# Performance work log

Measured on AMD Instinct MI355X. Metric: run time of the kernel, lower is better.

The kernel has to match this reference:

```python
"""One inference step of a hybrid diffusion / flow-matching trunk (DEPTH layers), two request groups, shared weights.

Each layer applies three sandwich-normed sub-layers. Each sub-layer is adaLN-modulated (shift, scale, gate taken from
SiLU(cond) @ w_mod[l] + b_mod[l]):
  1. half-step SwiGLU FFN (residual weight 1/2)
  2. parallel head-group token mixing
  3. half-step SwiGLU FFN (residual weight 1/2)
Token mixing uses one combined input projection whose columns feed four head groups (256 mixing channels each):
  A: bidirectional gated linear attention (GLA, chunked, 4 heads, low-rank data-dependent decay, per-direction gates)
  B: windowed grouped-query attention (+-128 tokens, 4 q / 2 kv heads, learned per-head sink logit, banded blocks)
  C: Fourier mixing: real part of the 2-D DFT over (positions, channels) in 4 channel groups of 64
  D: multi-head latent attention (low-rank q / kv compression, decoupled rotary key, 4 heads)
The group outputs are concatenated and passed through one output projection.

Group (i), context pass: x_prompt (BATCH, SEQ, D_MODEL), modulated by c_ctx (D_MODEL,); context reads only context.
Group (ii), denoising step: x_sample (DEC_BATCH, DEC_SEQ, D_MODEL), modulated by c (DEC_BATCH, D_MODEL). Latent tokens
  read latent tokens (per mixer pattern, 2-D axial rotary on the GRID_W-wide grid) plus the cached context tensors
  of PAST_LEN tokens.

Returns the tuple (y_prompt, y_sample, new_state_gla, new_swa_k, new_swa_v, new_mla_ckv, new_mla_krope):
  y_prompt       (BATCH, SEQ, D_MODEL)
  y_sample       (DEC_BATCH, DEC_SEQ, D_MODEL)
  new_state_gla  (BATCH, DEPTH, 2, GLA_HEADS, GLA_DK, GLA_DV)  final forward / backward context scan states
  new_swa_k      (BATCH, DEPTH, SEQ, SWA_KV_HEADS, HEAD_DIM)   context keys (no position)
  new_swa_v      (BATCH, DEPTH, SEQ, SWA_KV_HEADS, HEAD_DIM)   context values
  new_mla_ckv    (BATCH, DEPTH, SEQ, MLA_KV_RANK)              normalised compressed KV latent
  new_mla_krope  (BATCH, DEPTH, SEQ, MLA_ROPE)                 decoupled key (unrotated, context has no position)
The cache inputs state_gla, cache_swa_k, cache_swa_v, cache_mla_ckv and cache_mla_krope have the same layouts,
with leading dim DEC_BATCH and context length PAST_LEN.
"""
import jax, jax.numpy as jnp
from jax import lax
import numpy as np

D_MODEL = 1024
BATCH = 16
SEQ = 256
DEPTH = 4
DEC_BATCH = 4
DEC_SEQ = 4096
PAST_LEN = 256

GRID_W = 64
HEAD_DIM = 64
GLA_HEADS = 4
GLA_DK = 64
GLA_DV = 64
GLA_GATE_RANK = 16
GLA_TAU = 16.0
GLA_CHUNK = 64
SWA_Q_HEADS = 4
SWA_KV_HEADS = 2
SWA_REP = SWA_Q_HEADS // SWA_KV_HEADS
SWA_WINDOW = 128
SWA_BLOCK = 128
FNET_GROUPS = 4
FNET_GROUP_CH = 64
MLA_HEADS = 4
MLA_Q_RANK = 256
MLA_KV_RANK = 128
MLA_NOPE = 64
MLA_ROPE = 32
MLA_V = 64
D_FF = 2816
FFN_RES = 0.5
N_MOD = 9
ROPE_BASE = 10000.0
EPS = 1e-6
Q_BLOCK = 128
NEG_INF = -1e30

IN_SIZES = (
    GLA_HEADS * GLA_DK, GLA_HEADS * GLA_DK, GLA_HEADS * GLA_DV, GLA_HEADS * GLA_DV,
    GLA_GATE_RANK, GLA_GATE_RANK,
    SWA_Q_HEADS * HEAD_DIM, SWA_KV_HEADS * HEAD_DIM, SWA_KV_HEADS * HEAD_DIM,
    FNET_GROUPS * FNET_GROUP_CH,
    MLA_Q_RANK, MLA_KV_RANK, MLA_ROPE,
)
D_IN = sum(IN_SIZES)
MIX_WIDTH = GLA_HEADS * GLA_DV + SWA_Q_HEADS * HEAD_DIM + FNET_GROUPS * FNET_GROUP_CH + MLA_HEADS * MLA_V


def _rmsnorm(x, g):
    xf = x.astype(jnp.float32)
    y = xf * lax.rsqrt(jnp.mean(xf * xf, axis=-1, keepdims=True) + EPS)
    return (y * g.astype(jnp.float32)).astype(x.dtype)


def _split_cols(z):
    offs = np.cumsum(IN_SIZES)[:-1].tolist()
    return jnp.split(z, offs, axis=-1)


def _split_heads(z, n_heads):
    b, s, _ = z.shape
    return z.reshape(b, s, n_heads, -1).transpose(0, 2, 1, 3)


def _merge_heads(z):
    b, h, s, d = z.shape
    return z.transpose(0, 2, 1, 3).reshape(b, s, h * d)


def _rope_1d(x, pos):
    dim = x.shape[-1]
    inv = ROPE_BASE ** (-jnp.arange(0, dim, 2, dtype=jnp.float32) / dim)
    ang = pos[:, None] * inv[None, :]
    cos, sin = jnp.cos(ang), jnp.sin(ang)
    x1, x2 = jnp.split(x.astype(jnp.float32), 2, axis=-1)
    return jnp.concatenate([x1 * cos - x2 * sin, x2 * cos + x1 * sin], axis=-1).astype(x.dtype)


def _rope_axial(x):
    t = jnp.arange(x.shape[-2])
    rows = (t // GRID_W).astype(jnp.float32)
    cols = (t % GRID_W).astype(jnp.float32)
    half = x.shape[-1] // 2
    return jnp.concatenate([_rope_1d(x[..., :half], rows), _rope_1d(x[..., half:], cols)], axis=-1)


def _softmax_with_sink(s, sink):
    if sink is None:
        return jax.nn.softmax(s, axis=-1)
    sk = sink.astype(jnp.float32).reshape(sink.shape + (1,) * (s.ndim - 3))[None]
    m = jnp.maximum(jnp.max(s, axis=-1, keepdims=True), sk)
    e = jnp.exp(s - m)
    return e / (jnp.sum(e, axis=-1, keepdims=True) + jnp.exp(sk - m))


def _dense_attention(q, k, v, sink=None):
    """q [B,G,R,Sq,D], k [B,G,Sk,D], v [B,G,Sk,Dv]; swept over 128-query blocks."""
    b, g, r, sq, d = q.shape
    nq = sq // Q_BLOCK
    scale = d ** -0.5
    qb = jnp.moveaxis(q.reshape(b, g, r, nq, Q_BLOCK, d), 3, 0)

    def one_block(qblk):
        s = jnp.einsum("bgrqd,bgkd->bgrqk", qblk, k).astype(jnp.float32) * scale
        p = _softmax_with_sink(s, sink)
        return jnp.einsum("bgrqk,bgkd->bgrqd", p.astype(v.dtype), v)

    o = lax.map(one_block, qb)
    return jnp.moveaxis(o, 0, 3).reshape(b, g, r, sq, v.shape[-1])


def _window_attention(q, k, v, k_ctx, v_ctx, sink):
    """Banded +-SWA_WINDOW attention over latent keys plus all context keys, one softmax with sink.
    q [B,G,R,S,D]; k, v [B,G,S,D]; k_ctx, v_ctx [B,G,C,D]."""
    b, g, r, s, d = q.shape
    nb = s // SWA_BLOCK
    kw_len = 3 * SWA_BLOCK

    def bands(t):
        tb = jnp.pad(t, ((0, 0), (0, 0), (SWA_BLOCK, SWA_BLOCK), (0, 0))).reshape(b, g, nb + 2, SWA_BLOCK, t.shape[-1])
        return jnp.concatenate([tb[:, :, :-2], tb[:, :, 1:-1], tb[:, :, 2:]], axis=3)

    kw, vw = bands(k), bands(v)
    qb = q.reshape(b, g, r, nb, SWA_BLOCK, d)
    scale = d ** -0.5
    s_loc = jnp.einsum("bgrnqd,bgnkd->bgrnqk", qb, kw).astype(jnp.float32) * scale
    s_ctx = jnp.einsum("bgrnqd,bgcd->bgrnqc", qb, k_ctx).astype(jnp.float32) * scale
    qpos = jnp.arange(nb)[:, None, None] * SWA_BLOCK + jnp.arange(SWA_BLOCK)[None, :, None]
    kpos = jnp.arange(nb)[:, None, None] * SWA_BLOCK - SWA_BLOCK + jnp.arange(kw_len)[None, None, :]
    valid = (jnp.abs(qpos - kpos) <= SWA_WINDOW) & (kpos >= 0) & (kpos < s)
    s_loc = jnp.where(valid, s_loc, NEG_INF)
    p = _softmax_with_sink(jnp.concatenate([s_loc, s_ctx], axis=-1), sink).astype(v.dtype)
    o = (jnp.einsum("bgrnqk,bgnkd->bgrnqd", p[..., :kw_len], vw)
         + jnp.einsum("bgrnqc,bgcd->bgrnqd", p[..., kw_len:], v_ctx))
    return o.reshape(b, g, r, s, d)


def _gla_scan(q, k, v, log_a, s0):
    """Chunked gated linear attention. q,k,log_a [B,H,S,DK], v [B,H,S,DV], s0 [B,H,DK,DV].
    S_t = diag(a_t) S_{t-1} + k_t^T v_t,  o_t = q_t S_t."""
    b, h, s, _ = q.shape
    dv = v.shape[-1]
    n = s // GLA_CHUNK

    def chunks(t):
        return jnp.moveaxis(t.astype(jnp.float32).reshape(b, h, n, GLA_CHUNK, t.shape[-1]), 2, 0)

    causal = jnp.tril(jnp.ones((GLA_CHUNK, GLA_CHUNK), dtype=bool))

    def step(state, inp):
        qc, kc, vc, ac = inp
        cum = jnp.cumsum(ac, axis=-2)
        last = cum[..., -1:, :]
        q_dec = qc * jnp.exp(cum)
        k_inv = kc * jnp.exp(-cum)
        att = jnp.where(causal, jnp.einsum("bhid,bhjd->bhij", q_dec, k_inv), 0.0)
        o = jnp.einsum("bhij,bhjv->bhiv", att, vc) + jnp.einsum("bhid,bhdv->bhiv", q_dec, state)
        state = (jnp.exp(last)[..., 0, :, None] * state
                 + jnp.einsum("bhjd,bhjv->bhdv", kc * jnp.exp(last - cum), vc))
        return state, o

    state, o = lax.scan(step, s0.astype(jnp.float32), (chunks(q), chunks(k), chunks(v), chunks(log_a)))
    return jnp.moveaxis(o, 0, 2).reshape(b, h, s, dv), state


def _gla_mixer(q, k, v, r, a_f, a_b, lp, s0_f, s0_b):
    qh = _split_heads(q, GLA_HEADS) * (GLA_DK ** -0.5)
    kh = _split_heads(k, GLA_HEADS)
    vh = _split_heads(v, GLA_HEADS)

    def log_decay(a, i):
        logit = (a @ lp["gla_w_gate"][i] + lp["gla_b_gate"][i]).astype(jnp.float32)
        return _split_heads(jax.nn.log_sigmoid(logit) / GLA_TAU, GLA_HEADS)

    def flip(t):
        return jnp.flip(t, axis=2)

    o_f, st_f = _gla_scan(qh, kh, vh, log_decay(a_f, 0), s0_f)
    o_b, st_b = _gla_scan(flip(qh), flip(kh), flip(vh), flip(log_decay(a_b, 1)), s0_b)
    o = _rmsnorm(o_f + flip(o_b), lp["gla_g_out"]).astype(r.dtype)
    return _merge_heads(o) * jax.nn.silu(r), st_f, st_b


def _fourier_mix(z):
    b, s, _ = z.shape
    zg = z.astype(jnp.float32).reshape(b, s, FNET_GROUPS, FNET_GROUP_CH)
    y = jnp.fft.fft2(zg, axes=(1, 3), norm="ortho").real
    return y.reshape(b, s, FNET_GROUPS * FNET_GROUP_CH).astype(z.dtype)


def _mla_expand(c_kv, w_kv_b):
    b, s, _ = c_kv.shape
    kv = (c_kv @ w_kv_b).reshape(b, s, MLA_HEADS, MLA_NOPE + MLA_V).transpose(0, 2, 1, 3)
    return kv[..., :MLA_NOPE], kv[..., MLA_NOPE:]


def _token_mix(h, lp, ctx):
    """h [B,S,D]. ctx None: context path (returns context tensors); else latent path reading cached context."""
    b, s, _ = h.shape
    latent = ctx is not None
    (q_g, k_g, v_g, r_g, a_f, a_b, q_s, k_s, v_s, z_f, q_a, kv_a, k_r) = _split_cols(h @ lp["w_in"])

    if latent:
        s0_f, s0_b = ctx["gla"][:, 0], ctx["gla"][:, 1]
    else:
        s0_f = jnp.zeros((b, GLA_HEADS, GLA_DK, GLA_DV), jnp.float32)
        s0_b = s0_f
    o_gla, st_f, st_b = _gla_mixer(q_g, k_g, v_g, r_g, a_f, a_b, lp, s0_f, s0_b)

    qs = _split_heads(q_s, SWA_Q_HEADS)
    ks = _split_heads(k_s, SWA_KV_HEADS)
    vs = _split_heads(v_s, SWA_KV_HEADS)
    sink = lp["swa_sink"].reshape(SWA_KV_HEADS, SWA_REP)
    if latent:
        qs = _rope_axial(qs).reshape(b, SWA_KV_HEADS, SWA_REP, s, HEAD_DIM)
        o_swa = _window_attention(qs, _rope_axial(ks), vs, ctx["swa_k"], ctx["swa_v"], sink)
    else:
        o_swa = _dense_attention(qs.reshape(b, SWA_KV_HEADS, SWA_REP, s, HEAD_DIM), ks, vs, sink)
    o_swa = _merge_heads(o_swa.reshape(b, SWA_Q_HEADS, s, HEAD_DIM))

    o_fft = _fourier_mix(z_f)

    c_kv = _rmsnorm(kv_a, lp["mla_g_kv"])
    q_m = (_rmsnorm(q_a, lp["mla_g_q"]) @ lp["mla_w_q_b"]).reshape(b, s, MLA_HEADS, MLA_NOPE + MLA_ROPE).transpose(0, 2, 1, 3)
    k_nope, v_m = _mla_expand(c_kv, lp["mla_w_kv_b"])
    k_rope = k_r[:, None]
    if latent:
        q_m = jnp.concatenate([q_m[..., :MLA_NOPE], _rope_axial(q_m[..., MLA_NOPE:])], axis=-1)
        k_rope = _rope_axial(k_rope)
    k_m = jnp.concatenate([k_nope, jnp.broadcast_to(k_rope, (b, MLA_HEADS, s, MLA_ROPE))], axis=-1)
    if latent:
        c_len = ctx["mla_ckv"].shape[1]
        kc_nope, v_c = _mla_expand(ctx["mla_ckv"], lp["mla_w_kv_b"])
        k_c = jnp.concatenate([kc_nope, jnp.broadcast_to(ctx["mla_kr"][:, None], (b, MLA_HEADS, c_len, MLA_ROPE))], axis=-1)
        k_m = jnp.concatenate([k_c, k_m], axis=2)
        v_m = jnp.concatenate([v_c, v_m], axis=2)
    o_mla = _merge_heads(_dense_attention(q_m[:, :, None], k_m, v_m)[:, :, 0])

    out = jnp.concatenate([o_gla, o_swa, o_fft, o_mla], axis=-1) @ lp["w_out"]
    if latent:
        return out, None
    new_ctx = (jnp.stack([st_f, st_b], axis=1),
               k_s.reshape(b, s, SWA_KV_HEADS, HEAD_DIM),
               v_s.reshape(b, s, SWA_KV_HEADS, HEAD_DIM),
               c_kv, k_r)
    return out, new_ctx


def _swiglu(h, lp, i):
    return (jax.nn.silu(h @ lp["ffn_gate"][i]) * (h @ lp["ffn_up"][i])) @ lp["ffn_down"][i]


def _layer(x, mod, lp, ctx):
    """x [B,S,D]; mod [B or 1, 9*D] = (shift, scale, gate) x (ffn1, mix, ffn2)."""
    sh1, sc1, gt1, sh2, sc2, gt2, sh3, sc3, gt3 = jnp.split(mod[:, None, :].astype(x.dtype), N_MOD, axis=-1)
    g = lp["g_norm"]
    h = _rmsnorm(x, g[0]) * (1 + sc1) + sh1
    x = x + FFN_RES * gt1 * _rmsnorm(_swiglu(h, lp, 0), g[1])
    h = _rmsnorm(x, g[2]) * (1 + sc2) + sh2
    o, new_ctx = _token_mix(h, lp, ctx)
    x = x + gt2 * _rmsnorm(o, g[3])
    h = _rmsnorm(x, g[4]) * (1 + sc3) + sh3
    x = x + FFN_RES * gt3 * _rmsnorm(_swiglu(h, lp, 1), g[5])
    return x, new_ctx


def setup_inputs(seed: int = 0) -> dict:
    key = jax.random.key(seed)
    ks = jax.random.split(key, 26)
    D = D_MODEL

    def nrm(k, shape, scale):
        return jax.random.normal(k, shape, jnp.float32) * scale

    return {
        "x_prompt": nrm(ks[0], (BATCH, SEQ, D), 1.0),
        "x_sample": nrm(ks[1], (DEC_BATCH, DEC_SEQ, D), 1.0),
        "c": nrm(ks[2], (DEC_BATCH, D), 1.0),
        "state_gla": nrm(ks[3], (DEC_BATCH, DEPTH, 2, GLA_HEADS, GLA_DK, GLA_DV), 1.0),
        "cache_swa_k": nrm(ks[4], (DEC_BATCH, DEPTH, PAST_LEN, SWA_KV_HEADS, HEAD_DIM), 1.0),
        "cache_swa_v": nrm(ks[5], (DEC_BATCH, DEPTH, PAST_LEN, SWA_KV_HEADS, HEAD_DIM), 1.0),
        "cache_mla_ckv": nrm(ks[6], (DEC_BATCH, DEPTH, PAST_LEN, MLA_KV_RANK), 1.0),
        "cache_mla_krope": nrm(ks[7], (DEC_BATCH, DEPTH, PAST_LEN, MLA_ROPE), 1.0),
        "c_ctx": nrm(ks[8], (D,), 1.0),
        "w_mod": nrm(ks[9], (DEPTH, D, N_MOD * D), 0.5 * D ** -0.5),
        "b_mod": nrm(ks[10], (DEPTH, N_MOD * D), 0.02),
        "g_norm": 1.0 + nrm(ks[11], (DEPTH, 6, D), 0.02),
        "w_ffn_gate": nrm(ks[12], (DEPTH, 2, D, D_FF), D ** -0.5),
        "w_ffn_up": nrm(ks[13], (DEPTH, 2, D, D_FF), D ** -0.5),
        "w_ffn_down": nrm(ks[14], (DEPTH, 2, D_FF, D), D_FF ** -0.5),
        "w_in": nrm(ks[15], (DEPTH, D, D_IN), D ** -0.5),
        "gla_w_gate": nrm(ks[16], (DEPTH, 2, GLA_GATE_RANK, GLA_HEADS * GLA_DK), GLA_GATE_RANK ** -0.5),
        "gla_b_gate": nrm(ks[17], (DEPTH, 2, GLA_HEADS * GLA_DK), 0.1),
        "gla_g_out": 1.0 + nrm(ks[18], (DEPTH, GLA_DV), 0.02),
        "swa_sink": nrm(ks[19], (DEPTH, SWA_Q_HEADS), 0.1),
        "mla_g_q": 1.0 + nrm(ks[20], (DEPTH, MLA_Q_RANK), 0.02),
        "mla_g_kv": 1.0 + nrm(ks[21], (DEPTH, MLA_KV_RANK), 0.02),
        "mla_w_q_b": nrm(ks[22], (DEPTH, MLA_Q_RANK, MLA_HEADS * (MLA_NOPE + MLA_ROPE)), MLA_Q_RANK ** -0.5),
        "mla_w_kv_b": nrm(ks[23], (DEPTH, MLA_KV_RANK, MLA_HEADS * (MLA_NOPE + MLA_V)), MLA_KV_RANK ** -0.5),
        "w_out": nrm(ks[24], (DEPTH, MIX_WIDTH, D), MIX_WIDTH ** -0.5),
    }


def reference(x_prompt, x_sample, c, state_gla, cache_swa_k, cache_swa_v, cache_mla_ckv, cache_mla_krope,
              c_ctx, w_mod, b_mod, g_norm, w_ffn_gate, w_ffn_up, w_ffn_down, w_in, gla_w_gate, gla_b_gate,
              gla_g_out, swa_sink, mla_g_q, mla_g_kv, mla_w_q_b, mla_w_kv_b, w_out):
    y_prompt, y_sample = x_prompt, x_sample
    st_gla, st_k, st_v, st_ckv, st_kr = [], [], [], [], []
    for l in range(DEPTH):
        lp = {
            "w_in": w_in[l], "w_out": w_out[l], "g_norm": g_norm[l],
            "ffn_gate": w_ffn_gate[l], "ffn_up": w_ffn_up[l], "ffn_down": w_ffn_down[l],
            "gla_w_gate": gla_w_gate[l], "gla_b_gate": gla_b_gate[l], "gla_g_out": gla_g_out[l],
            "swa_sink": swa_sink[l], "mla_g_q": mla_g_q[l], "mla_g_kv": mla_g_kv[l],
            "mla_w_q_b": mla_w_q_b[l], "mla_w_kv_b": mla_w_kv_b[l],
        }
        mod_ctx = jax.nn.silu(c_ctx)[None, :] @ w_mod[l] + b_mod[l]
        mod_lat = jax.nn.silu(c) @ w_mod[l] + b_mod[l]

        y_prompt, (g_st, k_c, v_c, ckv_c, kr_c) = _layer(y_prompt, mod_ctx, lp, None)
        st_gla.append(g_st)
        st_k.append(k_c)
        st_v.append(v_c)
        st_ckv.append(ckv_c)
        st_kr.append(kr_c)

        ctx = {
            "gla": state_gla[:, l],
            "swa_k": cache_swa_k[:, l].transpose(0, 2, 1, 3),
            "swa_v": cache_swa_v[:, l].transpose(0, 2, 1, 3),
            "mla_ckv": cache_mla_ckv[:, l],
            "mla_kr": cache_mla_krope[:, l],
        }
        y_sample, _ = _layer(y_sample, mod_lat, lp, ctx)

    return (y_prompt, y_sample, jnp.stack(st_gla, axis=1), jnp.stack(st_k, axis=1), jnp.stack(st_v, axis=1),
            jnp.stack(st_ckv, axis=1), jnp.stack(st_kr, axis=1))
```

## Files before the change

### kernel.hip

```cpp
#include <hip/hip_runtime.h>
#include <hip/hip_cooperative_groups.h>
#include <cstdio>
#include <cstdint>
namespace cg = cooperative_groups;

#ifndef MULTI_LAUNCH
#define MULTI_LAUNCH 0
#endif

#define DI __device__ __forceinline__
typedef unsigned short bf16_t;
typedef short bf16x8 __attribute__((ext_vector_type(8)));
typedef short bf16x4 __attribute__((ext_vector_type(4)));
typedef float f32x16 __attribute__((ext_vector_type(16)));
typedef unsigned u32x4 __attribute__((ext_vector_type(4)));
typedef unsigned u32x2 __attribute__((ext_vector_type(2)));
#define MFMA32(a, b, c) __builtin_amdgcn_mfma_f32_32x32x16_bf16((a), (b), (c), 0, 0, 0)

constexpr int NT = 256, NW = NT / 64;
constexpr int DM = 1024, M_CTX = 4096, M_LAT = 16384, M_TOT = 20480, M_EXT = 21504;
constexpr int DFF = 2816, DIN = 2240;
constexpr float EPS = 1e-6f;
constexpr int SMEM_BYTES = 60 * 1024;
constexpr int PITCH = 72;
constexpr int ZQG = 0, ZKG = 256, ZVG = 512, ZRG = 768, ZAF = 1024, ZQS = 1056, ZKS = 1312, ZVS = 1440, ZF = 1568, ZQA = 1824, ZKVA = 2080, ZKR = 2208;
constexpr size_t O_YP = 0, O_YS = 4194304, O_ST = 20971520, O_SK = 23068672, O_SV = 25165824, O_CKV = 27262976, O_KR = 29360128;

struct Params {
  const float *x_prompt, *x_sample, *c, *state_gla, *cache_swa_k, *cache_swa_v, *cache_mla_ckv, *cache_mla_krope, *c_ctx,
      *w_mod, *b_mod, *g_norm, *w_gate, *w_up, *w_down, *w_in, *gla_w_gate, *gla_b_gate, *gla_g_out, *swa_sink, *mla_g_q,
      *mla_g_kv, *w_qb, *w_kvb, *w_out;
  float* out;
  float *X, *F, *MOD, *ROPE_S, *ROPE_M, *GLA_B, *GLA_DL;
  bf16_t *H, *TWL, *TWC, *WGU, *WD, *WIN, *WOUT, *WQB, *WKVB, *ACT, *Z, *QS, *KS, *VS, *CKV, *QLAT, *KR, *QM, *KV, *ABTL,
      *ABTC, *GLA_S, *MIX;
};

constexpr size_t al256(size_t x) { return (x + 255) & ~(size_t)255; }
constexpr size_t OFF_X = 0;
constexpr size_t OFF_H = OFF_X + al256((size_t)M_TOT * DM * 4);
constexpr size_t OFF_MOD = OFF_H + al256((size_t)M_TOT * DM * 2);
constexpr size_t OFF_ROPE_S = OFF_MOD + al256((size_t)4 * 5 * 9216 * 4);
constexpr size_t OFF_ROPE_M = OFF_ROPE_S + al256(64 * 16 * 2 * 4);
constexpr size_t OFF_TWL = OFF_ROPE_M + al256(64 * 8 * 2 * 4);
constexpr size_t OFF_TWC = OFF_TWL + al256((size_t)4096 * 8192 * 2);
constexpr size_t OFF_WGU = OFF_TWC + al256((size_t)256 * 512 * 2);
constexpr size_t OFF_WD = OFF_WGU + al256((size_t)2 * 5632 * 1024 * 2);
constexpr size_t OFF_WIN = OFF_WD + al256((size_t)2 * 1024 * DFF * 2);
constexpr size_t OFF_WOUT = OFF_WIN + al256((size_t)2304 * 1024 * 2);
constexpr size_t OFF_WQB = OFF_WOUT + al256((size_t)1024 * 1024 * 2);
constexpr size_t OFF_WKVB = OFF_WQB + al256((size_t)384 * 256 * 2);
constexpr size_t OFF_Z = OFF_WKVB + al256((size_t)512 * 128 * 2);
constexpr size_t OFF_QS = OFF_Z + al256((size_t)M_TOT * DIN * 2);
constexpr size_t OFF_KS = OFF_QS + al256((size_t)M_TOT * 256 * 2);
constexpr size_t OFF_VS = OFF_KS + al256((size_t)M_EXT * 128 * 2);
constexpr size_t OFF_CKV = OFF_VS + al256((size_t)M_EXT * 128 * 2);
constexpr size_t OFF_QLAT = OFF_CKV + al256((size_t)M_EXT * 128 * 2);
constexpr size_t OFF_KR = OFF_QLAT + al256((size_t)M_TOT * 256 * 2);
constexpr size_t OFF_QM = OFF_KR + al256((size_t)M_EXT * 32 * 2);
constexpr size_t OFF_KV = OFF_QM + al256((size_t)M_TOT * 384 * 2);
constexpr size_t OFF_ABTL = OFF_KV + al256((size_t)M_EXT * 512 * 2);
constexpr size_t OFF_ABTC = OFF_ABTL + al256((size_t)4 * 256 * 8192 * 2);
constexpr size_t OFF_GLA_B = OFF_ABTC + al256((size_t)16 * 256 * 512 * 2);
constexpr size_t OFF_GLA_DL = OFF_GLA_B + al256((size_t)2560 * 4096 * 4);
constexpr size_t OFF_GLA_S = OFF_GLA_DL + al256((size_t)2560 * 64 * 4);
constexpr size_t OFF_MIX = OFF_GLA_S + al256((size_t)2560 * 4096 * 2);
constexpr size_t OFF_BAR = OFF_MIX + al256((size_t)M_TOT * 1024 * 2);
constexpr size_t OFF_END0 = OFF_BAR + al256(16384);
constexpr size_t OFF_ACTEND = OFF_QS + al256((size_t)M_TOT * DFF * 2);
constexpr size_t WS_NEED = OFF_END0 > OFF_ACTEND ? OFF_END0 : OFF_ACTEND;
struct PArg { const float* in[25]; float* out; unsigned char* ws; };
#define GAS __attribute__((address_space(1)))
struct PArgG { GAS const float* in[25]; GAS float* out; GAS unsigned char* ws; };
DI Params make_params(const PArg& a0) {
  const PArgG& a = *(const PArgG*)&a0;
  Params p;
  p.x_prompt = (const float*)a.in[0];
  p.x_sample = (const float*)a.in[1];
  p.c = (const float*)a.in[2];
  p.state_gla = (const float*)a.in[3];
  p.cache_swa_k = (const float*)a.in[4];
  p.cache_swa_v = (const float*)a.in[5];
  p.cache_mla_ckv = (const float*)a.in[6];
  p.cache_mla_krope = (const float*)a.in[7];
  p.c_ctx = (const float*)a.in[8];
  p.w_mod = (const float*)a.in[9];
  p.b_mod = (const float*)a.in[10];
  p.g_norm = (const float*)a.in[11];
  p.w_gate = (const float*)a.in[12];
  p.w_up = (const float*)a.in[13];
  p.w_down = (const float*)a.in[14];
  p.w_in = (const float*)a.in[15];
  p.gla_w_gate = (const float*)a.in[16];
  p.gla_b_gate = (const float*)a.in[17];
  p.gla_g_out = (const float*)a.in[18];
  p.swa_sink = (const float*)a.in[19];
  p.mla_g_q = (const float*)a.in[20];
  p.mla_g_kv = (const float*)a.in[21];
  p.w_qb = (const float*)a.in[22];
  p.w_kvb = (const float*)a.in[23];
  p.w_out = (const float*)a.in[24];
  p.out = (float*)a.out;
  p.X = (float*)(GAS float*)(a.ws + OFF_X);
  p.H = (bf16_t*)(GAS bf16_t*)(a.ws + OFF_H);
  p.MOD = (float*)(GAS float*)(a.ws + OFF_MOD);
  p.ROPE_S = (float*)(GAS float*)(a.ws + OFF_ROPE_S);
  p.ROPE_M = (float*)(GAS float*)(a.ws + OFF_ROPE_M);
  p.TWL = (bf16_t*)(GAS bf16_t*)(a.ws + OFF_TWL);
  p.TWC = (bf16_t*)(GAS bf16_t*)(a.ws + OFF_TWC);
  p.WGU = (bf16_t*)(GAS bf16_t*)(a.ws + OFF_WGU);
  p.WD = (bf16_t*)(GAS bf16_t*)(a.ws + OFF_WD);
  p.WIN = (bf16_t*)(GAS bf16_t*)(a.ws + OFF_WIN);
  p.WOUT = (bf16_t*)(GAS bf16_t*)(a.ws + OFF_WOUT);
  p.WQB = (bf16_t*)(GAS bf16_t*)(a.ws + OFF_WQB);
  p.WKVB = (bf16_t*)(GAS bf16_t*)(a.ws + OFF_WKVB);
  p.Z = (bf16_t*)(GAS bf16_t*)(a.ws + OFF_Z);
  p.QS = (bf16_t*)(GAS bf16_t*)(a.ws + OFF_QS);
  p.KS = (bf16_t*)(GAS bf16_t*)(a.ws + OFF_KS);
  p.VS = (bf16_t*)(GAS bf16_t*)(a.ws + OFF_VS);
  p.CKV = (bf16_t*)(GAS bf16_t*)(a.ws + OFF_CKV);
  p.QLAT = (bf16_t*)(GAS bf16_t*)(a.ws + OFF_QLAT);
  p.KR = (bf16_t*)(GAS bf16_t*)(a.ws + OFF_KR);
  p.QM = (bf16_t*)(GAS bf16_t*)(a.ws + OFF_QM);
  p.KV = (bf16_t*)(GAS bf16_t*)(a.ws + OFF_KV);
  p.ABTL = (bf16_t*)(GAS bf16_t*)(a.ws + OFF_ABTL);
  p.ABTC = (bf16_t*)(GAS bf16_t*)(a.ws + OFF_ABTC);
  p.GLA_B = (float*)(GAS float*)(a.ws + OFF_GLA_B);
  p.GLA_DL = (float*)(GAS float*)(a.ws + OFF_GLA_DL);
  p.GLA_S = (bf16_t*)(GAS bf16_t*)(a.ws + OFF_GLA_S);
  p.MIX = (bf16_t*)(GAS bf16_t*)(a.ws + OFF_MIX);
  p.F = (float*)(GAS float*)(a.ws + OFF_Z);
  p.ACT = (bf16_t*)(GAS bf16_t*)(a.ws + OFF_QS);
  return p;
}

DI int ltid() { int t = __builtin_amdgcn_workitem_id_x(); asm volatile("" : "+v"(t)); return t; }
DI int lbid() { int t = __builtin_amdgcn_workgroup_id_x(); asm volatile("" : "+s"(t)); return t; }
DI bf16_t f2bf(float x) { unsigned u = __float_as_uint(x); u += 0x7fffu + ((u >> 16) & 1u); return (bf16_t)(u >> 16); }
DI float bf2f(bf16_t b) { return __uint_as_float(((unsigned)b) << 16); }
DI unsigned pack2(float a, float b) { return (unsigned)f2bf(a) | ((unsigned)f2bf(b) << 16); }
DI float wave_sum(float v) {
#pragma unroll
  for (int o = 32; o > 0; o >>= 1) v += __shfl_xor(v, o);
  return v;
}
DI float silu_f(float x) { return x / (1.f + __expf(-x)); }
DI int crow(int r, int h) { return (r & 3) + 8 * (r >> 2) + 4 * h; }


#define XB_TMO      128
#define XB_XCNT(j)  (256  + 64 * (j))
#define XB_XSUB(j)  (1280 + 64 * (j))
#define XB_XGEN(j)  (2304 + 64 * (j))
#define XB_TOP      3328
#define XB_TOPGEN   3392
#define XCD_BAR_WORDS 3456
#define XB_SPIN_CAP (1u << 22)
#define LAS __attribute__((address_space(3)))
DI unsigned xb_ld(unsigned* p) { return __hip_atomic_load(p, __ATOMIC_RELAXED, __HIP_MEMORY_SCOPE_AGENT); }
DI unsigned xb_add(unsigned* p, unsigned v) { return __hip_atomic_fetch_add(p, v, __ATOMIC_RELAXED, __HIP_MEMORY_SCOPE_AGENT); }
DI unsigned xb_xcc_id() { return (unsigned)__builtin_amdgcn_s_getreg((3 << 11) | 20) & 0xFu; }
#define XB_SPIN(cond, bar) do { unsigned _sp = 0; while (cond) { __builtin_amdgcn_s_sleep(1); \
    if ((++_sp & 255u) == 0u) { if (xb_ld(&(bar)[XB_TMO])) break; if (_sp > XB_SPIN_CAP) { atomicAdd(&(bar)[XB_TMO], 1u); break; } } } } while (0)
struct XcdBarrier { unsigned* bar; unsigned x; volatile LAS unsigned* st; };
DI XcdBarrier xcd_barrier_post(unsigned* bar, volatile LAS unsigned* st) {
  XcdBarrier b; b.bar = bar; b.x = xb_xcc_id(); b.st = st;
  if (threadIdx.x == 0) (void)xb_add(&bar[XB_XCNT(b.x)], 1u);
  return b;
}
DI void xcd_barrier_complete(unsigned* bar, unsigned x, unsigned& nloc, unsigned& nx) {
  const unsigned G = gridDim.x * gridDim.y * gridDim.z;
  unsigned sum, cnt, mine, sp = 0u;
  for (;;) {
    sum = 0u; cnt = 0u; mine = 0u;
#pragma unroll
    for (unsigned j = 0; j < 16; ++j) { const unsigned c = xb_ld(&bar[XB_XCNT(j)]); sum += c; cnt += (c > 0u) ? 1u : 0u; mine = (j == x) ? c : mine; }
    if (sum == G) break;
    __builtin_amdgcn_s_sleep(1);
    if ((++sp & 255u) == 0u) { if (xb_ld(&bar[XB_TMO])) break; if (sp > XB_SPIN_CAP) { atomicAdd(&bar[XB_TMO], 1u); break; } }
  }
  nloc = mine > 0u ? mine : 1u; nx = cnt > 0u ? cnt : 1u;
}
DI void xcd_barrier(const XcdBarrier& b) {
  asm volatile("s_waitcnt vmcnt(0)" ::: "memory");
  __syncthreads();
  if (threadIdx.x == 0) {
    unsigned* bar = b.bar;
    __builtin_amdgcn_s_waitcnt(0);
    unsigned nloc = b.st[0], nx = b.st[1];
    if (nloc == 0u) { xcd_barrier_complete(bar, b.x, nloc, nx); b.st[0] = nloc; b.st[1] = nx; }
    const unsigned old = xb_add(&bar[XB_XSUB(b.x)], 1u);
    const unsigned gen = old / nloc;
    if (old + 1u == (gen + 1u) * nloc) {
      __builtin_amdgcn_fence(__ATOMIC_RELEASE, "agent");
      asm volatile("s_waitcnt vmcnt(0)" ::: "memory");
      const unsigned og = xb_add(&bar[XB_TOP], 1u);
      const unsigned tg = og / nx;
      if (og + 1u == (tg + 1u) * nx) xb_add(&bar[XB_TOPGEN], 1u);
      else XB_SPIN(xb_ld(&bar[XB_TOPGEN]) == tg, bar);
      __builtin_amdgcn_fence(__ATOMIC_ACQUIRE, "agent");
      xb_add(&bar[XB_XGEN(b.x)], 1u);
      asm volatile("s_waitcnt vmcnt(0)" ::: "memory");
    } else {
      XB_SPIN(xb_ld(&bar[XB_XGEN(b.x)]) == gen, bar);
      __builtin_amdgcn_fence(__ATOMIC_ACQUIRE, "agent");
      asm volatile("s_waitcnt vmcnt(0)" ::: "memory");
    }
  }
  __syncthreads();
}

template <class Epi>
DI void gemm_tile(const bf16_t* __restrict__ A, int lda, const bf16_t* __restrict__ Bt, int ldb, int K, int m0, int n0,
                  unsigned char* smem, const Epi& epi) {
  bf16_t* sA = (bf16_t*)smem;
  bf16_t* sB = sA + 128 * PITCH;
  const int tid = ltid(), lane = tid & 63, wid = tid >> 6, wm = wid >> 1, wn = wid & 1, l31 = lane & 31, h = lane >> 5;
  f32x16 acc[2][2];
#pragma unroll
  for (int a = 0; a < 2; ++a)
#pragma unroll
    for (int b = 0; b < 2; ++b)
#pragma unroll
      for (int i = 0; i < 16; ++i) acc[a][b][i] = 0.f;
  const int lrow = tid >> 3, lkc = tid & 7;
  u32x4 ra0, ra1, ra2, ra3, rb0, rb1, rb2, rb3, qa0, qa1, qa2, qa3, qb0, qb1, qb2, qb3;
  const bf16_t* Ap = A + (size_t)(m0 + lrow) * lda + lkc * 8;
  const bf16_t* Bp = Bt + (size_t)(n0 + lrow) * ldb + lkc * 8;
  const size_t sa32 = (size_t)32 * lda, sb32 = (size_t)32 * ldb;
#define GLOADP(kk) { const bf16_t* a2 = Ap + (kk); const bf16_t* b2 = Bp + (kk); \
    ra0 = *(const u32x4*)(a2); ra1 = *(const u32x4*)(a2 + sa32); ra2 = *(const u32x4*)(a2 + 2 * sa32); ra3 = *(const u32x4*)(a2 + 3 * sa32); \
    rb0 = *(const u32x4*)(b2); rb1 = *(const u32x4*)(b2 + sb32); rb2 = *(const u32x4*)(b2 + 2 * sb32); rb3 = *(const u32x4*)(b2 + 3 * sb32); }
#define GLOADQ(kk) { const bf16_t* a2 = Ap + (kk); const bf16_t* b2 = Bp + (kk); \
    qa0 = *(const u32x4*)(a2); qa1 = *(const u32x4*)(a2 + sa32); qa2 = *(const u32x4*)(a2 + 2 * sa32); qa3 = *(const u32x4*)(a2 + 3 * sa32); \
    qb0 = *(const u32x4*)(b2); qb1 = *(const u32x4*)(b2 + sb32); qb2 = *(const u32x4*)(b2 + 2 * sb32); qb3 = *(const u32x4*)(b2 + 3 * sb32); }
#define GCOMPUTE() _Pragma("unroll") for (int ks = 0; ks < 4; ++ks) { \
      bf16x8 af0 = *(const bf16x8*)(sA + (wm * 64 + l31) * PITCH + ks * 16 + h * 8); \
      bf16x8 af1 = *(const bf16x8*)(sA + (wm * 64 + 32 + l31) * PITCH + ks * 16 + h * 8); \
      bf16x8 bf0 = *(const bf16x8*)(sB + (wn * 64 + l31) * PITCH + ks * 16 + h * 8); \
      bf16x8 bf1 = *(const bf16x8*)(sB + (wn * 64 + 32 + l31) * PITCH + ks * 16 + h * 8); \
      acc[0][0] = MFMA32(bf0, af0, acc[0][0]); acc[0][1] = MFMA32(bf0, af1, acc[0][1]); \
      acc[1][0] = MFMA32(bf1, af0, acc[1][0]); acc[1][1] = MFMA32(bf1, af1, acc[1][1]); }
  bf16_t* wA = sA + lrow * PITCH + lkc * 8;
  bf16_t* wB = sB + lrow * PITCH + lkc * 8;
  GLOADP(0);
  GLOADQ(64);
  for (int k0 = 0; k0 < K; k0 += 128) {
    __syncthreads();
    *(u32x4*)(wA) = ra0; *(u32x4*)(wA + 32 * PITCH) = ra1; *(u32x4*)(wA + 64 * PITCH) = ra2; *(u32x4*)(wA + 96 * PITCH) = ra3;
    *(u32x4*)(wB) = rb0; *(u32x4*)(wB + 32 * PITCH) = rb1; *(u32x4*)(wB + 64 * PITCH) = rb2; *(u32x4*)(wB + 96 * PITCH) = rb3;
    __syncthreads();
    { const int kn = (k0 + 128 < K) ? k0 + 128 : k0; GLOADP(kn); }
    GCOMPUTE();
    __syncthreads();
    *(u32x4*)(wA) = qa0; *(u32x4*)(wA + 32 * PITCH) = qa1; *(u32x4*)(wA + 64 * PITCH) = qa2; *(u32x4*)(wA + 96 * PITCH) = qa3;
    *(u32x4*)(wB) = qb0; *(u32x4*)(wB + 32 * PITCH) = qb1; *(u32x4*)(wB + 64 * PITCH) = qb2; *(u32x4*)(wB + 96 * PITCH) = qb3;
    __syncthreads();
    { const int kn = (k0 + 192 < K) ? k0 + 192 : k0 + 64; GLOADQ(kn); }
    GCOMPUTE();
  }
#undef GLOADP
#undef GLOADQ
#undef GCOMPUTE
  epi(acc, m0 + wm * 64, n0 + wn * 64, l31, h);
}

struct EpiF32 {
  float* C; int ldc;
  DI void operator()(const f32x16 (&acc)[2][2], int mb0, int nb0, int l31, int h) const {
#pragma unroll
    for (int nb = 0; nb < 2; ++nb)
#pragma unroll
      for (int mb = 0; mb < 2; ++mb) {
        float* row = C + (size_t)(mb0 + mb * 32 + l31) * ldc + nb0 + nb * 32 + 4 * h;
#pragma unroll
        for (int g = 0; g < 4; ++g)
          *(float4*)(row + 8 * g) = make_float4(acc[nb][mb][4 * g], acc[nb][mb][4 * g + 1], acc[nb][mb][4 * g + 2], acc[nb][mb][4 * g + 3]);
      }
  }
};
struct EpiBf16 {
  bf16_t* C; int ldc; float scale; int ncols;
  DI void operator()(const f32x16 (&acc)[2][2], int mb0, int nb0, int l31, int h) const {
#pragma unroll
    for (int nb = 0; nb < 2; ++nb)
#pragma unroll
      for (int mb = 0; mb < 2; ++mb) {
        const int col0 = nb0 + nb * 32 + 4 * h;
        bf16_t* row = C + (size_t)(mb0 + mb * 32 + l31) * ldc + col0;
#pragma unroll
        for (int g = 0; g < 4; ++g) {
          if (col0 + 8 * g < ncols) {
            uint2 w;
            w.x = pack2(acc[nb][mb][4 * g] * scale, acc[nb][mb][4 * g + 1] * scale);
            w.y = pack2(acc[nb][mb][4 * g + 2] * scale, acc[nb][mb][4 * g + 3] * scale);
            *(uint2*)(row + 8 * g) = w;
          }
        }
      }
  }
};
struct EpiGateUp {
  bf16_t* C;
  DI void operator()(const f32x16 (&acc)[2][2], int mb0, int nb0, int l31, int h) const {
#pragma unroll
    for (int mb = 0; mb < 2; ++mb) {
      bf16_t* row = C + (size_t)(mb0 + mb * 32 + l31) * DFF + (nb0 >> 1) + 4 * h;
#pragma unroll
      for (int g = 0; g < 4; ++g) {
        float v[4];
#pragma unroll
        for (int i = 0; i < 4; ++i) v[i] = silu_f(acc[0][mb][4 * g + i]) * acc[1][mb][4 * g + i];
        uint2 w; w.x = pack2(v[0], v[1]); w.y = pack2(v[2], v[3]);
        *(uint2*)(row + 8 * g) = w;
      }
    }
  }
};
struct EpiWin {
  bf16_t* Z; float* out; int l;
  DI void operator()(const f32x16 (&acc)[2][2], int mb0, int nb0, int l31, int h) const {
#pragma unroll
    for (int nb = 0; nb < 2; ++nb)
#pragma unroll
      for (int mb = 0; mb < 2; ++mb) {
        const int m = mb0 + mb * 32 + l31;
        const int col0 = nb0 + nb * 32 + 4 * h;
        bf16_t* row = Z + (size_t)m * DIN + col0;
#pragma unroll
        for (int g = 0; g < 4; ++g) {
          const int col = col0 + 8 * g;
          if (col < DIN) {
            uint2 w;
            w.x = pack2(acc[nb][mb][4 * g], acc[nb][mb][4 * g + 1]);
            w.y = pack2(acc[nb][mb][4 * g + 2], acc[nb][mb][4 * g + 3]);
            *(uint2*)(row + 8 * g) = w;
            if (m < M_CTX) {
              const int b = m >> 8, s = m & 255;
              const size_t tok = (size_t)((b * 4 + l) * 256 + s);
              float* dst = nullptr;
              if (col >= ZKS && col < ZVS) dst = out + O_SK + tok * 128 + (col - ZKS);
              else if (col >= ZVS && col < ZF) dst = out + O_SV + tok * 128 + (col - ZVS);
              else if (col >= ZKR) dst = out + O_KR + tok * 32 + (col - ZKR);
              if (dst) *(float4*)dst = make_float4(acc[nb][mb][4 * g], acc[nb][mb][4 * g + 1], acc[nb][mb][4 * g + 2], acc[nb][mb][4 * g + 3]);
            }
          }
        }
      }
  }
};
struct EpiQm {
  bf16_t* C; const float* rope_m;
  DI void operator()(const f32x16 (&acc)[2][2], int mb0, int nb0, int l31, int h) const {
#pragma unroll
    for (int nb = 0; nb < 2; ++nb) {
      const int cb = nb0 + nb * 32;
      const bool isrope = ((cb >> 5) % 3) == 2;
#pragma unroll
      for (int mb = 0; mb < 2; ++mb) {
        const int m = mb0 + mb * 32 + l31;
        float v[16];
#pragma unroll
        for (int i = 0; i < 16; ++i) v[i] = acc[nb][mb][i];
        if (isrope && m >= M_CTX) {
          const int t = (m - M_CTX) & 4095;
          const int prow = t >> 6, pcol = t & 63;
#pragma unroll
          for (int half = 0; half < 2; ++half) {
            const int pos = half ? pcol : prow;
#pragma unroll
            for (int i = 0; i < 4; ++i) {
              const int j = 4 * h + i;
              const float cs = rope_m[(pos * 8 + j) * 2], sn = rope_m[(pos * 8 + j) * 2 + 1];
              const float x1 = v[8 * half + i], x2 = v[8 * half + 4 + i];
              v[8 * half + i] = x1 * cs - x2 * sn;
              v[8 * half + 4 + i] = x2 * cs + x1 * sn;
            }
          }
        }
        bf16_t* row = C + (size_t)m * 384 + cb + 4 * h;
#pragma unroll
        for (int g = 0; g < 4; ++g) {
          uint2 w; w.x = pack2(v[4 * g], v[4 * g + 1]); w.y = pack2(v[4 * g + 2], v[4 * g + 3]);
          *(uint2*)(row + 8 * g) = w;
        }
      }
    }
  }
};

DI void mod_item(const Params& p, int it, unsigned char* smem) {
  float* sc = (float*)smem;
  float* red = sc + 5 * 1024;
  const int tid = ltid(), lane = tid & 63, wid = tid >> 6;
  const int l = it / 144, n = (it % 144) * 64 + lane;
  __syncthreads();
  for (int e = tid; e < 5 * 1024; e += NT) {
    const int i = e >> 10, k = e & 1023;
    const float v = i == 0 ? p.c_ctx[k] : p.c[(i - 1) * 1024 + k];
    sc[e] = v / (1.f + expf(-v));
  }
  __syncthreads();
  float a0 = 0, a1 = 0, a2 = 0, a3 = 0, a4 = 0;
  const float* w = p.w_mod + ((size_t)l * 1024 + wid * 256) * 9216 + n;
#pragma unroll 8
  for (int k = 0; k < 256; ++k) {
    const float wv = w[(size_t)k * 9216];
    const int kk = wid * 256 + k;
    a0 += sc[kk] * wv; a1 += sc[1024 + kk] * wv; a2 += sc[2048 + kk] * wv; a3 += sc[3072 + kk] * wv; a4 += sc[4096 + kk] * wv;
  }
  red[(wid * 5 + 0) * 64 + lane] = a0; red[(wid * 5 + 1) * 64 + lane] = a1; red[(wid * 5 + 2) * 64 + lane] = a2;
  red[(wid * 5 + 3) * 64 + lane] = a3; red[(wid * 5 + 4) * 64 + lane] = a4;
  __syncthreads();
  for (int e = tid; e < 320; e += NT) {
    const int i = e >> 6, cl = e & 63;
    float s = 0.f;
    for (int w4 = 0; w4 < 4; ++w4) s += red[(w4 * 5 + i) * 64 + cl];
    const int col = (it % 144) * 64 + cl;
    p.MOD[(size_t)(l * 5 + i) * 9216 + col] = s + p.b_mod[(size_t)l * 9216 + col];
  }
}

DI void phase_init(const Params& p, unsigned char* smem) {
  const int nb = gridDim.x, bid = lbid(), tid = ltid();
  for (int it = bid; it < 1602; it += nb) {
    if (it < 576) mod_item(p, it, smem);
    else if (it < 1600) {
      const int r0 = (it - 576) * 4;
      for (int e = tid; e < 4 * 1024; e += NT) {
        const int r = r0 + (e >> 10), k8 = (e & 1023) * 8;
        unsigned w[4];
#pragma unroll
        for (int j = 0; j < 4; ++j) {
          float v[2];
#pragma unroll
          for (int q = 0; q < 2; ++q) {
            const int k = k8 + 2 * j + q;
            const int idx = (r * (k & 4095)) & 4095;
            const float ang = (float)idx * (1.0f / 2048.0f);
            v[q] = k < 4096 ? cospif(ang) : -sinpif(ang);
          }
          w[j] = pack2(v[0], v[1]);
        }
        *(uint4*)(p.TWL + (size_t)r * 8192 + k8) = make_uint4(w[0], w[1], w[2], w[3]);
      }
    } else if (it == 1600) {
      for (int e = tid; e < 256 * 512; e += NT) {
        const int r = e >> 9, k = e & 511;
        const int idx = (r * (k & 255)) & 255;
        const float ang = (float)idx * (1.0f / 128.0f);
        p.TWC[e] = f2bf(k < 256 ? cospif(ang) : -sinpif(ang));
      }
    } else {
      for (int e = tid; e < 64 * 16; e += NT) {
        const int pos = e >> 4, j = e & 15;
        const float inv = powf(10000.0f, -(float)(2 * j) / 32.0f);
        const float ang = (float)pos * inv;
        p.ROPE_S[e * 2] = cosf(ang); p.ROPE_S[e * 2 + 1] = sinf(ang);
      }
      for (int e = tid; e < 64 * 8; e += NT) {
        const int pos = e >> 3, j = e & 7;
        const float inv = powf(10000.0f, -(float)(2 * j) / 16.0f);
        const float ang = (float)pos * inv;
        p.ROPE_M[e * 2] = cosf(ang); p.ROPE_M[e * 2 + 1] = sinf(ang);
      }
    }
  }
}

DI void conv_tile(const float* __restrict__ src, int N, bf16_t* __restrict__ dst, int K, int kt, int nt, int mode, unsigned char* smem) {
  float* ts = (float*)smem;
  const int tid = ltid();
  __syncthreads();
#pragma unroll
  for (int i = 0; i < 4; ++i) {
    const int r = (tid >> 4) + 16 * i, c4 = (tid & 15) * 4;
    const float4 v = *(const float4*)(src + (size_t)(kt * 64 + r) * N + nt * 64 + c4);
    ts[r * 65 + c4] = v.x; ts[r * 65 + c4 + 1] = v.y; ts[r * 65 + c4 + 2] = v.z; ts[r * 65 + c4 + 3] = v.w;
  }
  __syncthreads();
  const int nl = tid >> 2, ks = (tid & 3) * 16;
  const int n = nt * 64 + nl;
  int drow = n;
  if (mode == 1) drow = (n >> 5) * 64 + (n & 31);
  else if (mode == 2) drow = (n >> 5) * 64 + 32 + (n & 31);
  unsigned w[8];
#pragma unroll
  for (int j = 0; j < 8; ++j) w[j] = pack2(ts[(ks + 2 * j) * 65 + nl], ts[(ks + 2 * j + 1) * 65 + nl]);
  bf16_t* d = dst + (size_t)drow * K + kt * 64 + ks;
  *(uint4*)d = make_uint4(w[0], w[1], w[2], w[3]);
  *(uint4*)(d + 8) = make_uint4(w[4], w[5], w[6], w[7]);
}
DI void convert_layer(const Params& p, int l, unsigned char* smem) {
  for (int t = lbid(); t < 5080; t += gridDim.x) {
    if (t < 2816) {
      const int q = t / 704, r = t % 704, i = q >> 1, which = q & 1;
      const float* src = (which ? p.w_up : p.w_gate) + (size_t)(l * 2 + i) * 1024 * DFF;
      conv_tile(src, DFF, p.WGU + (size_t)i * 5632 * 1024, 1024, r / 44, r % 44, 1 + which, smem);
    } else if (t < 4224) {
      const int q = (t - 2816) / 704, r = (t - 2816) % 704;
      conv_tile(p.w_down + (size_t)(l * 2 + q) * DFF * 1024, 1024, p.WD + (size_t)q * 1024 * DFF, DFF, r / 16, r % 16, 0, smem);
    } else if (t < 4784) {
      const int r = t - 4224;
      conv_tile(p.w_in + (size_t)l * 1024 * DIN, DIN, p.WIN, 1024, r / 35, r % 35, 0, smem);
    } else if (t < 5040) {
      const int r = t - 4784;
      conv_tile(p.w_out + (size_t)l * 1024 * 1024, 1024, p.WOUT, 1024, r / 16, r % 16, 0, smem);
    } else if (t < 5064) {
      const int r = t - 5040;
      conv_tile(p.w_qb + (size_t)l * 256 * 384, 384, p.WQB, 256, r / 6, r % 6, 0, smem);
    } else {
      const int r = t - 5064;
      conv_tile(p.w_kvb + (size_t)l * 128 * 512, 512, p.WKVB, 128, r / 8, r % 8, 0, smem);
    }
  }
}

struct EwArgs {
  const float *xin_ctx, *xin_lat; float *xout_ctx, *xout_lat;
  const float* F; int lu, gate_idx, gpost_idx; float res_w;
  int do_norm, ln, sc_idx, sh_idx, gpre_idx;
};
DI void phase_ew(const Params& p, const EwArgs& a) {
  const int lane = ltid() & 63, gw = lbid() * NW + (ltid() >> 6), gs = gridDim.x * NW;
  for (int r = gw; r < M_TOT; r += gs) {
    const int mi = r < M_CTX ? 0 : 1 + ((r - M_CTX) >> 12);
    const float* xs = r < M_CTX ? a.xin_ctx + (size_t)r * DM : a.xin_lat + (size_t)(r - M_CTX) * DM;
    float4 x[4];
#pragma unroll
    for (int j = 0; j < 4; ++j) x[j] = *(const float4*)(xs + lane * 4 + 256 * j);
    if (a.F) {
      const float* fr = a.F + (size_t)r * DM;
      const float* gate = p.MOD + (size_t)(a.lu * 5 + mi) * 9216 + a.gate_idx * 1024;
      const float* gp = p.g_norm + (size_t)(a.lu * 6 + a.gpost_idx) * 1024;
      float4 f[4]; float ss = 0.f;
#pragma unroll
      for (int j = 0; j < 4; ++j) { f[j] = *(const float4*)(fr + lane * 4 + 256 * j); ss += f[j].x * f[j].x + f[j].y * f[j].y + f[j].z * f[j].z + f[j].w * f[j].w; }
      ss = wave_sum(ss);
      const float rs = rsqrtf(ss * (1.f / 1024.f) + EPS) * a.res_w;
      float* xo = r < M_CTX ? a.xout_ctx + (size_t)r * DM : a.xout_lat + (size_t)(r - M_CTX) * DM;
#pragma unroll
      for (int j = 0; j < 4; ++j) {
        const float4 g = *(const float4*)(gate + lane * 4 + 256 * j), q = *(const float4*)(gp + lane * 4 + 256 * j);
        x[j].x += g.x * (f[j].x * rs * q.x); x[j].y += g.y * (f[j].y * rs * q.y); x[j].z += g.z * (f[j].z * rs * q.z); x[j].w += g.w * (f[j].w * rs * q.w);
        *(float4*)(xo + lane * 4 + 256 * j) = x[j];
      }
    }
    if (a.do_norm) {
      float ss = 0.f;
#pragma unroll
      for (int j = 0; j < 4; ++j) ss += x[j].x * x[j].x + x[j].y * x[j].y + x[j].z * x[j].z + x[j].w * x[j].w;
      ss = wave_sum(ss);
      const float rs = rsqrtf(ss * (1.f / 1024.f) + EPS);
      const float* sc = p.MOD + (size_t)(a.ln * 5 + mi) * 9216 + a.sc_idx * 1024;
      const float* sh = p.MOD + (size_t)(a.ln * 5 + mi) * 9216 + a.sh_idx * 1024;
      const float* gp = p.g_norm + (size_t)(a.ln * 6 + a.gpre_idx) * 1024;
      bf16_t* hr = p.H + (size_t)r * DM;
#pragma unroll
      for (int j = 0; j < 4; ++j) {
        const float4 s = *(const float4*)(sc + lane * 4 + 256 * j), t = *(const float4*)(sh + lane * 4 + 256 * j), q = *(const float4*)(gp + lane * 4 + 256 * j);
        uint2 w;
        w.x = pack2(x[j].x * rs * q.x * (1.f + s.x) + t.x, x[j].y * rs * q.y * (1.f + s.y) + t.y);
        w.y = pack2(x[j].z * rs * q.z * (1.f + s.z) + t.z, x[j].w * rs * q.w * (1.f + s.w) + t.w);
        *(uint2*)(hr + lane * 4 + 256 * j) = w;
      }
    }
  }
}

DI void prep_item(const Params& p, int l, int it, unsigned char* smem) {
  const int tid = ltid(), lane = tid & 63, wid = tid >> 6;
  const int r0 = it * 32;
  if (r0 >= M_TOT) {
    for (int e = tid; e < 32 * 128; e += NT) {
      const int rr = e >> 7, cc = e & 127, idx = r0 - M_TOT + rr, b = idx >> 8, j = idx & 255;
      const size_t src = ((size_t)(b * 4 + l) * 256 + j) * 128 + cc;
      const size_t dst = (size_t)(r0 + rr) * 128 + cc;
      p.KS[dst] = f2bf(p.cache_swa_k[src]);
      p.VS[dst] = f2bf(p.cache_swa_v[src]);
      p.CKV[dst] = f2bf(p.cache_mla_ckv[src]);
    }
    for (int e = tid; e < 32 * 32; e += NT) {
      const int rr = e >> 5, cc = e & 31, idx = r0 - M_TOT + rr, b = idx >> 8, j = idx & 255;
      p.KR[(size_t)(r0 + rr) * 32 + cc] = f2bf(p.cache_mla_krope[((size_t)(b * 4 + l) * 256 + j) * 32 + cc]);
    }
    return;
  }
  const bool lat = r0 >= M_CTX;
  for (int e = tid; e < 32 * 128; e += NT) {
    const int rr = e >> 7, rem = e & 127, head = rem >> 5, half = (rem >> 4) & 1, j = rem & 15;
    const int r = r0 + rr;
    const bf16_t* z = p.Z + (size_t)r * DIN;
    const int d1 = head * 64 + half * 32 + j, d2 = d1 + 16;
    float x1 = bf2f(z[ZQS + d1]), x2 = bf2f(z[ZQS + d2]);
    float cs = 1.f, sn = 0.f;
    if (lat) { const int t = (r - M_CTX) & 4095; const int pos = half ? (t & 63) : (t >> 6); cs = p.ROPE_S[(pos * 16 + j) * 2]; sn = p.ROPE_S[(pos * 16 + j) * 2 + 1]; }
    p.QS[(size_t)r * 256 + d1] = f2bf((x1 * cs - x2 * sn) * 0.125f);
    p.QS[(size_t)r * 256 + d2] = f2bf((x2 * cs + x1 * sn) * 0.125f);
    if (head < 2) {
      x1 = bf2f(z[ZKS + d1]); x2 = bf2f(z[ZKS + d2]);
      p.KS[(size_t)r * 128 + d1] = f2bf(x1 * cs - x2 * sn);
      p.KS[(size_t)r * 128 + d2] = f2bf(x2 * cs + x1 * sn);
      p.VS[(size_t)r * 128 + d1] = z[ZVS + d1];
      p.VS[(size_t)r * 128 + d2] = z[ZVS + d2];
    }
  }
  for (int e = tid; e < 32 * 16; e += NT) {
    const int rr = e >> 4, half = (e >> 3) & 1, j = e & 7, r = r0 + rr;
    const bf16_t* z = p.Z + (size_t)r * DIN + ZKR;
    const int d1 = half * 16 + j, d2 = d1 + 8;
    const float x1 = bf2f(z[d1]), x2 = bf2f(z[d2]);
    float cs = 1.f, sn = 0.f;
    if (lat) { const int t = (r - M_CTX) & 4095; const int pos = half ? (t & 63) : (t >> 6); cs = p.ROPE_M[(pos * 8 + j) * 2]; sn = p.ROPE_M[(pos * 8 + j) * 2 + 1]; }
    p.KR[(size_t)r * 32 + d1] = f2bf(x1 * cs - x2 * sn);
    p.KR[(size_t)r * 32 + d2] = f2bf(x2 * cs + x1 * sn);
  }
  for (int rr = wid; rr < 32; rr += NW) {
    const int r = r0 + rr;
    const bf16_t* z = p.Z + (size_t)r * DIN;
    {
      const float a = bf2f(z[ZKVA + lane]), b = bf2f(z[ZKVA + 64 + lane]);
      const float rs = rsqrtf(wave_sum(a * a + b * b) * (1.f / 128.f) + EPS);
      const float o0 = a * rs * p.mla_g_kv[l * 128 + lane], o1 = b * rs * p.mla_g_kv[l * 128 + 64 + lane];
      p.CKV[(size_t)r * 128 + lane] = f2bf(o0); p.CKV[(size_t)r * 128 + 64 + lane] = f2bf(o1);
      if (!lat) {
        const int b_ = r >> 8, s = r & 255;
        float* dst = p.out + O_CKV + ((size_t)(b_ * 4 + l) * 256 + s) * 128;
        dst[lane] = o0; dst[64 + lane] = o1;
      }
    }
    {
      float v[4]; float ss = 0.f;
#pragma unroll
      for (int j = 0; j < 4; ++j) { v[j] = bf2f(z[ZQA + lane + 64 * j]); ss += v[j] * v[j]; }
      const float rs = rsqrtf(wave_sum(ss) * (1.f / 256.f) + EPS);
#pragma unroll
      for (int j = 0; j < 4; ++j) p.QLAT[(size_t)r * 256 + lane + 64 * j] = f2bf(v[j] * rs * p.mla_g_q[l * 256 + lane + 64 * j]);
    }
  }
  {
    float* tw = (float*)smem;
    __syncthreads();
    if (tid < 64) tw[tid] = cospif((float)tid * (1.f / 32.f));
    __syncthreads();
    const int tk = tid & 31, og = tid >> 5, g = og >> 1, type = og & 1;
    const int r = r0 + tk;
    float zr[64];
    {
      const uint4* zp = (const uint4*)(p.Z + (size_t)r * DIN + ZF + g * 64);
#pragma unroll
      for (int q = 0; q < 8; ++q) {
        const uint4 u = zp[q];
        const unsigned uu[4] = {u.x, u.y, u.z, u.w};
#pragma unroll
        for (int j = 0; j < 4; ++j) { zr[q * 8 + 2 * j] = __uint_as_float(uu[j] << 16); zr[q * 8 + 2 * j + 1] = __uint_as_float(uu[j] & 0xffff0000u); }
      }
    }
    bf16_t* dst;
    int dstride;
    if (lat) { const int b = (r - M_CTX) >> 12, s = (r - M_CTX) & 4095; dst = p.ABTL + ((size_t)b * 256 + g * 64) * 8192 + type * 4096 + s; dstride = 8192; }
    else { const int b = r >> 8, s = r & 255; dst = p.ABTC + ((size_t)b * 256 + g * 64) * 512 + type * 256 + s; dstride = 512; }
    const int off = type ? 48 : 0;
    for (int cp = 0; cp < 64; ++cp) {
      float acc = 0.f; int idx = off;
#pragma unroll
      for (int c = 0; c < 64; ++c) { acc += zr[c] * tw[idx & 63]; idx += cp; }
      dst[(size_t)cp * dstride] = f2bf(acc);
    }
  }
}

DI void gla_cum(const Params& p, int l, int head, int dir, int row0, int rstep, float* sa, float* qt, f32x16& cum, float& last) {
  const int tid = ltid(), dk = tid & 63, quarter = tid >> 6;
  __syncthreads();
  for (int e = tid; e < 64 * 16; e += NT) {
    const int i = e >> 4, rr = e & 15;
    sa[e] = bf2f(p.Z[(size_t)(row0 + i * rstep) * DIN + ZAF + dir * 16 + rr]);
  }
  __syncthreads();
  float wg[16];
  const float* W = p.gla_w_gate + ((size_t)(l * 2 + dir) * 16) * 256 + head * 64 + dk;
#pragma unroll
  for (int rr = 0; rr < 16; ++rr) wg[rr] = W[rr * 256];
  const float bg = p.gla_b_gate[(l * 2 + dir) * 256 + head * 64 + dk];
  float run = 0.f;
#pragma unroll
  for (int ii = 0; ii < 16; ++ii) {
    const int i = quarter * 16 + ii;
    float lg = bg;
#pragma unroll
    for (int rr = 0; rr < 16; ++rr) lg += sa[i * 16 + rr] * wg[rr];
    const float ls = -(fmaxf(-lg, 0.f) + log1pf(expf(-fabsf(lg))));
    run += ls * (1.f / 16.f);
    cum[ii] = run;
  }
  qt[quarter * 64 + dk] = run;
  __syncthreads();
  float offs = 0.f, tot = 0.f;
#pragma unroll
  for (int q = 0; q < 4; ++q) { const float v = qt[q * 64 + dk]; tot += v; if (q < quarter) offs += v; }
#pragma unroll
  for (int ii = 0; ii < 16; ++ii) cum[ii] += offs;
  last = tot;
}

DI void gla_seq_info(int sq_global, int& grp, int& b, int& head, int& dir, int& S, int& base) {
  if (sq_global < 32) { grp = 1; b = sq_global >> 3; head = (sq_global >> 1) & 3; dir = sq_global & 1; S = 4096; base = M_CTX + b * 4096; }
  else { const int s = sq_global - 32; grp = 0; b = s >> 3; head = (s >> 1) & 3; dir = s & 1; S = 256; base = b * 256; }
}

DI void gla_pass_a(const Params& p, int l, int ci, unsigned char* smem) {
  float* sa = (float*)smem;
  float* qt = sa + 1024;
  bf16_t* kdT = (bf16_t*)(qt + 256);
  bf16_t* vT = kdT + 64 * PITCH;
  const int tid = ltid(), lane = tid & 63, wid = tid >> 6, dk = tid & 63, quarter = tid >> 6, l31 = lane & 31, h = lane >> 5;
  int sqg, c;
  if (ci < 2048) { sqg = ci >> 6; c = ci & 63; } else { sqg = 32 + ((ci - 2048) >> 2); c = (ci - 2048) & 3; }
  int grp, b, head, dir, S, base;
  gla_seq_info(sqg, grp, b, head, dir, S, base);
  const int row0 = dir ? base + S - 1 - 64 * c : base + 64 * c, rstep = dir ? -1 : 1;
  f32x16 cum; float last;
  gla_cum(p, l, head, dir, row0, rstep, sa, qt, cum, last);
  unsigned kw[8], vw[8];
#pragma unroll
  for (int j = 0; j < 8; ++j) {
    float kv[2], vv[2];
#pragma unroll
    for (int q = 0; q < 2; ++q) {
      const int ii = 2 * j + q, i = quarter * 16 + ii;
      const bf16_t* z = p.Z + (size_t)(row0 + i * rstep) * DIN;
      kv[q] = bf2f(z[ZKG + head * 64 + dk]) * expf(last - cum[ii]);
      vv[q] = bf2f(z[ZVG + head * 64 + dk]);
    }
    kw[j] = pack2(kv[0], kv[1]); vw[j] = pack2(vv[0], vv[1]);
  }
  *(uint4*)(kdT + dk * PITCH + quarter * 16) = make_uint4(kw[0], kw[1], kw[2], kw[3]);
  *(uint4*)(kdT + dk * PITCH + quarter * 16 + 8) = make_uint4(kw[4], kw[5], kw[6], kw[7]);
  *(uint4*)(vT + dk * PITCH + quarter * 16) = make_uint4(vw[0], vw[1], vw[2], vw[3]);
  *(uint4*)(vT + dk * PITCH + quarter * 16 + 8) = make_uint4(vw[4], vw[5], vw[6], vw[7]);
  if (quarter == 0) p.GLA_DL[(size_t)ci * 64 + dk] = expf(last);
  __syncthreads();
  const int wr = wid >> 1, wc = wid & 1;
  f32x16 acc;
#pragma unroll
  for (int i = 0; i < 16; ++i) acc[i] = 0.f;
#pragma unroll
  for (int ks = 0; ks < 4; ++ks) {
    const bf16x8 a = *(const bf16x8*)(kdT + (wr * 32 + l31) * PITCH + ks * 16 + h * 8);
    const bf16x8 bb = *(const bf16x8*)(vT + (wc * 32 + l31) * PITCH + ks * 16 + h * 8);
    acc = MFMA32(a, bb, acc);
  }
  float* Bc = p.GLA_B + (size_t)ci * 4096;
#pragma unroll
  for (int i = 0; i < 16; ++i) Bc[(wr * 32 + crow(i, h)) * 64 + wc * 32 + l31] = acc[i];
}

DI void gla_pass_b(const Params& p, int l, int sqg) {
  const int tid = ltid(), dv = tid >> 2, dk0 = (tid & 3) * 16;
  int grp, b, head, dir, S, base;
  gla_seq_info(sqg, grp, b, head, dir, S, base);
  const int nch = S >> 6;
  const int ci0 = grp ? sqg * 64 : 2048 + (sqg - 32) * 4;
  f32x16 s;
  if (grp) {
    const float* s0 = p.state_gla + ((((size_t)b * 4 + l) * 2 + dir) * 4 + head) * 4096;
#pragma unroll
    for (int j = 0; j < 16; ++j) s[j] = s0[(dk0 + j) * 64 + dv];
  } else {
#pragma unroll
    for (int j = 0; j < 16; ++j) s[j] = 0.f;
  }
  f32x16 bn, dn;
  {
    const float* Bc = p.GLA_B + (size_t)ci0 * 4096; const float* dl = p.GLA_DL + (size_t)ci0 * 64;
#pragma unroll
    for (int j = 0; j < 16; ++j) { bn[j] = Bc[(dk0 + j) * 64 + dv]; dn[j] = dl[dk0 + j]; }
  }
  for (int c = 0; c < nch; ++c) {
    const size_t ci = ci0 + c;
    const f32x16 bc = bn, dc = dn;
    {
      const size_t cn = ci0 + (c + 1 < nch ? c + 1 : c);
      const float* Bc = p.GLA_B + cn * 4096; const float* dl = p.GLA_DL + cn * 64;
#pragma unroll
      for (int j = 0; j < 16; ++j) { bn[j] = Bc[(dk0 + j) * 64 + dv]; dn[j] = dl[dk0 + j]; }
    }
    u32x4 w0, w1;
    w0[0] = pack2(s[0], s[1]); w0[1] = pack2(s[2], s[3]); w0[2] = pack2(s[4], s[5]); w0[3] = pack2(s[6], s[7]);
    w1[0] = pack2(s[8], s[9]); w1[1] = pack2(s[10], s[11]); w1[2] = pack2(s[12], s[13]); w1[3] = pack2(s[14], s[15]);
    bf16_t* Sd = p.GLA_S + ci * 4096 + dv * 64 + dk0;
    *(u32x4*)Sd = w0;
    *(u32x4*)(Sd + 8) = w1;
#pragma unroll
    for (int j = 0; j < 16; ++j) s[j] = dc[j] * s[j] + bc[j];
  }
  if (!grp) {
    float* so = p.out + O_ST + ((((size_t)b * 4 + l) * 2 + dir) * 4 + head) * 4096;
#pragma unroll
    for (int j = 0; j < 16; ++j) so[(dk0 + j) * 64 + dv] = s[j];
  }
}

DI void gla_pass_c(const Params& p, int l, int item, unsigned char* smem) {
  float* sa = (float*)smem;
  float* qt = sa + 1024;
  bf16_t* qd = (bf16_t*)(qt + 256);
  bf16_t* ki = qd + 64 * PITCH;
  bf16_t* vT = ki + 64 * PITCH;
  bf16_t* stT = vT + 64 * PITCH;
  float* osum = (float*)(stT + 64 * PITCH);
  const int tid = ltid(), lane = tid & 63, wid = tid >> 6, dk = tid & 63, quarter = tid >> 6, l31 = lane & 31, h = lane >> 5;
  int grp, b, head, c, S, base, nch;
  if (item < 1024) { grp = 1; b = item >> 8; head = (item >> 6) & 3; c = item & 63; S = 4096; base = M_CTX + b * 4096; nch = 64; }
  else { const int it = item - 1024; grp = 0; b = it >> 4; head = (it >> 2) & 3; c = it & 3; S = 256; base = b * 256; nch = 4; }
  const int wd = wid >> 1, wp = wid & 1;
  for (int dir = 0; dir < 2; ++dir) {
    const int cs = dir ? nch - 1 - c : c;
    const int sq = b * 8 + head * 2 + dir;
    const size_t ci = grp ? (size_t)sq * 64 + cs : 2048 + (size_t)sq * 4 + cs;
    const int row0 = dir ? base + S - 1 - 64 * cs : base + 64 * cs, rstep = dir ? -1 : 1;
    f32x16 cum; float last;
    gla_cum(p, l, head, dir, row0, rstep, sa, qt, cum, last);
    unsigned vw[8];
#pragma unroll
    for (int j = 0; j < 8; ++j) {
      float vv[2];
#pragma unroll
      for (int q = 0; q < 2; ++q) {
        const int ii = 2 * j + q, i = quarter * 16 + ii;
        const bf16_t* z = p.Z + (size_t)(row0 + i * rstep) * DIN;
        const float e = expf(cum[ii]);
        qd[i * PITCH + dk] = f2bf(bf2f(z[ZQG + head * 64 + dk]) * 0.125f * e);
        ki[i * PITCH + dk] = f2bf(bf2f(z[ZKG + head * 64 + dk]) / e);
        vv[q] = bf2f(z[ZVG + head * 64 + dk]);
      }
      vw[j] = pack2(vv[0], vv[1]);
    }
    *(uint4*)(vT + dk * PITCH + quarter * 16) = make_uint4(vw[0], vw[1], vw[2], vw[3]);
    *(uint4*)(vT + dk * PITCH + quarter * 16 + 8) = make_uint4(vw[4], vw[5], vw[6], vw[7]);
    {
      const bf16_t* Sg = p.GLA_S + ci * 4096;
      for (int e = tid; e < 512; e += NT) { const int r = e >> 3, cc = (e & 7) * 8; *(uint4*)(stT + r * PITCH + cc) = *(const uint4*)(Sg + r * 64 + cc); }
    }
    __syncthreads();
    f32x16 acco;
#pragma unroll
    for (int i = 0; i < 16; ++i) acco[i] = 0.f;
#pragma unroll
    for (int ks = 0; ks < 4; ++ks) {
      const bf16x8 a = *(const bf16x8*)(stT + (wd * 32 + l31) * PITCH + ks * 16 + h * 8);
      const bf16x8 bb = *(const bf16x8*)(qd + (wp * 32 + l31) * PITCH + ks * 16 + h * 8);
      acco = MFMA32(a, bb, acco);
    }
    for (int jb = 0; jb <= wp; ++jb) {
      f32x16 att;
#pragma unroll
      for (int i = 0; i < 16; ++i) att[i] = 0.f;
#pragma unroll
      for (int ks = 0; ks < 4; ++ks) {
        const bf16x8 a = *(const bf16x8*)(ki + (jb * 32 + l31) * PITCH + ks * 16 + h * 8);
        const bf16x8 bb = *(const bf16x8*)(qd + (wp * 32 + l31) * PITCH + ks * 16 + h * 8);
        att = MFMA32(a, bb, att);
      }
      const int ipos = wp * 32 + l31;
#pragma unroll
      for (int i = 0; i < 16; ++i) if (jb * 32 + crow(i, h) > ipos) att[i] = 0.f;
#pragma unroll
      for (int s = 0; s < 2; ++s) {
        union { bf16x8 v; unsigned u[4]; } pf;
#pragma unroll
        for (int j = 0; j < 4; ++j) pf.u[j] = pack2(att[8 * s + 2 * j], att[8 * s + 2 * j + 1]);
        union { bf16x8 v; bf16x4 hlf[2]; } vf;
        vf.hlf[0] = *(const bf16x4*)(vT + (wd * 32 + l31) * PITCH + jb * 32 + 16 * s + 4 * h);
        vf.hlf[1] = *(const bf16x4*)(vT + (wd * 32 + l31) * PITCH + jb * 32 + 16 * s + 8 + 4 * h);
        acco = MFMA32(vf.v, pf.v, acco);
      }
    }
    {
      const int i = wp * 32 + l31, tl = dir ? 63 - i : i;
#pragma unroll
      for (int r = 0; r < 16; ++r) {
        float* o = osum + tl * 65 + wd * 32 + crow(r, h);
        if (dir) *o += acco[r]; else *o = acco[r];
      }
    }
  }
  __syncthreads();
  const float g = p.gla_g_out[l * 64 + lane];
  for (int t = wid; t < 64; t += NW) {
    const float v = osum[t * 65 + lane];
    const float rs = rsqrtf(wave_sum(v * v) * (1.f / 64.f) + EPS);
    const int row = base + 64 * c + t;
    const float rg = bf2f(p.Z[(size_t)row * DIN + ZRG + head * 64 + lane]);
    p.MIX[(size_t)row * 1024 + head * 64 + lane] = f2bf(v * rs * g * silu_f(rg));
  }
}

struct AttnJob {
  const bf16_t* Q; int ldq;
  const bf16_t* K1; int ldk1;
  const bf16_t* K2; int ldk2;
  const bf16_t* V; int ldv;
  int ctx_row0, nctx;
  int loc_row0, loc_pos0, nloc;
  int qrow0, qpos0;
  int window;
  float scale; int has_sink; float sink;
  bf16_t* O; int ldo;
};
template <int DQ>
DI void attn_block(const AttnJob& jb, unsigned char* smem) {
  constexpr int NKS = DQ / 16, KP = DQ + 8, NCH = DQ / 8;
  bf16_t* sK = (bf16_t*)smem;
  bf16_t* sVt = sK + 64 * KP;
  const int tid = ltid(), lane = tid & 63, wid = tid >> 6, l31 = lane & 31, h = lane >> 5;
  const int qr = jb.qrow0 + wid * 32 + l31;
  bf16x8 qf[NKS];
#pragma unroll
  for (int ks = 0; ks < NKS; ++ks) qf[ks] = *(const bf16x8*)(jb.Q + (size_t)qr * jb.ldq + ks * 16 + h * 8);
  const int qpos = jb.qpos0 + wid * 32 + l31;
  f32x16 o[2];
#pragma unroll
  for (int d = 0; d < 2; ++d)
#pragma unroll
    for (int i = 0; i < 16; ++i) o[d][i] = 0.f;
  float m = -1e30f, lsum = 0.f;
  const int nt = jb.nctx + jb.nloc;
  const int kc0 = tid, kc1 = tid + NT, kc2 = tid + 2 * NT;
  const int kk0 = kc0 / NCH, kd0 = kc0 % NCH, kk1 = kc1 / NCH, kd1 = kc1 % NCH, kk2 = kc2 / NCH, kd2 = kc2 % NCH;
  const int vk0 = tid & 63, vd0 = tid >> 6, vd1 = (tid + NT) >> 6;
  u32x4 kr0, kr1, kr2 = {0u, 0u, 0u, 0u}, vr0, vr1;
#define ATT_KLD(key, dc, krow) ((dc) < 8 ? *(const u32x4*)(jb.K1 + (size_t)((krow) + (key)) * jb.ldk1 + (dc) * 8) \
                                       : *(const u32x4*)(jb.K2 + (size_t)((krow) + (key)) * jb.ldk2 + ((dc) - 8) * 8))
#define ATT_LOAD(tt) { const int kr_ = (tt) < jb.nctx ? jb.ctx_row0 + 64 * (tt) : jb.loc_row0 + jb.loc_pos0 + 64 * ((tt) - jb.nctx); \
    kr0 = ATT_KLD(kk0, kd0, kr_); kr1 = ATT_KLD(kk1, kd1, kr_); if (NCH > 8) kr2 = ATT_KLD(kk2, kd2, kr_); \
    vr0 = *(const u32x4*)(jb.V + (size_t)(kr_ + vk0) * jb.ldv + vd0 * 8); vr1 = *(const u32x4*)(jb.V + (size_t)(kr_ + vk0) * jb.ldv + vd1 * 8); }
#define ATT_VST(v, dc) { _Pragma("unroll") for (int j = 0; j < 4; ++j) { \
      sVt[((dc) * 8 + 2 * j) * PITCH + vk0] = (bf16_t)((v)[j] & 0xffffu); sVt[((dc) * 8 + 2 * j + 1) * PITCH + vk0] = (bf16_t)((v)[j] >> 16); } }
  ATT_LOAD(0);
  for (int t = 0; t < nt; ++t) {
    int kpos0; bool masked;
    if (t < jb.nctx) { kpos0 = 0; masked = false; }
    else { kpos0 = jb.loc_pos0 + 64 * (t - jb.nctx); masked = jb.window > 0; }
    __syncthreads();
    *(u32x4*)(sK + kk0 * KP + kd0 * 8) = kr0;
    *(u32x4*)(sK + kk1 * KP + kd1 * 8) = kr1;
    if (NCH > 8) *(u32x4*)(sK + kk2 * KP + kd2 * 8) = kr2;
    ATT_VST(vr0, vd0);
    ATT_VST(vr1, vd1);
    __syncthreads();
    { const int tn = t + 1 < nt ? t + 1 : t; ATT_LOAD(tn); }
    f32x16 st[2];
#pragma unroll
    for (int kb = 0; kb < 2; ++kb) {
#pragma unroll
      for (int i = 0; i < 16; ++i) st[kb][i] = 0.f;
#pragma unroll
      for (int ks = 0; ks < NKS; ++ks) {
        const bf16x8 a = *(const bf16x8*)(sK + (kb * 32 + l31) * KP + ks * 16 + h * 8);
        st[kb] = MFMA32(a, qf[ks], st[kb]);
      }
    }
    float mx = -1e30f;
#pragma unroll
    for (int kb = 0; kb < 2; ++kb)
#pragma unroll
      for (int i = 0; i < 16; ++i) {
        float s = st[kb][i] * jb.scale;
        if (masked) {
          const int kp = kpos0 + kb * 32 + crow(i, h);
          const int d = qpos - kp;
          if (d > jb.window || d < -jb.window) s = -1e30f;
        }
        st[kb][i] = s;
        mx = fmaxf(mx, s);
      }
    mx = fmaxf(mx, __shfl_xor(mx, 32));
    const float mn = fmaxf(m, mx);
    const float alpha = __expf(m - mn);
    m = mn;
    float ps = 0.f;
#pragma unroll
    for (int kb = 0; kb < 2; ++kb)
#pragma unroll
      for (int i = 0; i < 16; ++i) { const float pv = __expf(st[kb][i] - mn); st[kb][i] = pv; ps += pv; }
    lsum = lsum * alpha + ps;
#pragma unroll
    for (int d = 0; d < 2; ++d)
#pragma unroll
      for (int i = 0; i < 16; ++i) o[d][i] *= alpha;
#pragma unroll
    for (int kb = 0; kb < 2; ++kb)
#pragma unroll
      for (int s = 0; s < 2; ++s) {
        union { bf16x8 v; unsigned u[4]; } pf;
#pragma unroll
        for (int j = 0; j < 4; ++j) pf.u[j] = pack2(st[kb][8 * s + 2 * j], st[kb][8 * s + 2 * j + 1]);
#pragma unroll
        for (int d = 0; d < 2; ++d) {
          union { bf16x8 v; bf16x4 hlf[2]; } vf;
          vf.hlf[0] = *(const bf16x4*)(sVt + (d * 32 + l31) * PITCH + kb * 32 + 16 * s + 4 * h);
          vf.hlf[1] = *(const bf16x4*)(sVt + (d * 32 + l31) * PITCH + kb * 32 + 16 * s + 8 + 4 * h);
          o[d] = MFMA32(vf.v, pf.v, o[d]);
        }
      }
  }
  lsum += __shfl_xor(lsum, 32);
  float inv;
  if (jb.has_sink) {
    const float mf = fmaxf(m, jb.sink);
    const float corr = __expf(m - mf);
    inv = corr / (lsum * corr + __expf(jb.sink - mf));
  } else inv = 1.f / lsum;
  bf16_t* orow = jb.O + (size_t)qr * jb.ldo;
#pragma unroll
  for (int d = 0; d < 2; ++d)
#pragma unroll
    for (int g = 0; g < 4; ++g) {
      uint2 w;
      w.x = pack2(o[d][4 * g] * inv, o[d][4 * g + 1] * inv);
      w.y = pack2(o[d][4 * g + 2] * inv, o[d][4 * g + 3] * inv);
      *(uint2*)(orow + d * 32 + 8 * g + 4 * h) = w;
    }
}

DI void mla_item(const Params& p, int l, int grp, int it, unsigned char* smem) {
  AttnJob j;
  int b, head, qb;
  if (grp) { b = it >> 7; head = (it >> 5) & 3; qb = it & 31; } else { b = it >> 3; head = (it >> 1) & 3; qb = it & 1; }
  const int base = grp ? M_CTX + b * 4096 : b * 256;
  j.Q = p.QM + head * 96; j.ldq = 384;
  j.K1 = p.KV + head * 128; j.ldk1 = 512; j.K2 = p.KR; j.ldk2 = 32; j.V = p.KV + head * 128 + 64; j.ldv = 512;
  j.ctx_row0 = M_TOT + b * 256; j.nctx = grp ? 4 : 0;
  j.loc_row0 = base; j.loc_pos0 = 0; j.nloc = grp ? 64 : 4;
  j.qrow0 = base + qb * 128; j.qpos0 = qb * 128; j.window = 0;
  j.scale = 0.10206207261596577f; j.has_sink = 0; j.sink = 0.f;
  j.O = p.MIX + 768 + head * 64; j.ldo = 1024;
  attn_block<96>(j, smem);
}
DI void swa_item(const Params& p, int l, int grp, int it, unsigned char* smem) {
  AttnJob j;
  int b, hq, qb;
  if (grp) { b = it >> 7; hq = (it >> 5) & 3; qb = it & 31; } else { b = it >> 3; hq = (it >> 1) & 3; qb = it & 1; }
  const int base = grp ? M_CTX + b * 4096 : b * 256;
  const int g = hq >> 1;
  j.Q = p.QS + hq * 64; j.ldq = 256;
  j.K1 = p.KS + g * 64; j.ldk1 = 128; j.K2 = p.KS; j.ldk2 = 128; j.V = p.VS + g * 64; j.ldv = 128;
  j.ctx_row0 = M_TOT + b * 256; j.nctx = grp ? 4 : 0;
  if (grp) {
    const int lo = qb > 0 ? (qb - 1) * 128 : 0, hi = qb < 31 ? (qb + 2) * 128 : 4096;
    j.loc_pos0 = lo; j.nloc = (hi - lo) >> 6; j.window = 128;
  } else { j.loc_pos0 = 0; j.nloc = 4; j.window = 0; }
  j.loc_row0 = base;
  j.qrow0 = base + qb * 128; j.qpos0 = qb * 128;
  j.scale = 1.0f;
  j.has_sink = 1; j.sink = p.swa_sink[l * 4 + hq];
  j.O = p.MIX + 256 + hq * 64; j.ldo = 1024;
  attn_block<64>(j, smem);
}

DI bool tile_swz(int i, int nN, int T, int& tm, int& tn) {
  const int bid = lbid(), slots = gridDim.x >> 3;
  const int L = (i * 8 + (bid & 7)) * slots + (bid >> 3);
  if (L >= T) return false;
  const int pw = 8 * nN, pnl = L / pw, rem = L - pnl * pw;
  tn = rem >> 3; tm = pnl * 8 + (rem & 7);
  return true;
}
DI void phase_gemm_gu(const Params& p, int i, unsigned char* smem) {
  EpiGateUp epi{p.ACT};
  const bf16_t* W = p.WGU + (size_t)i * 5632 * 1024;
  { int tm, tn; const int nit = (160 * 44 + gridDim.x - 1) / gridDim.x + 8; for (int i = 0; i < nit; ++i) if (tile_swz(i, 44, 160 * 44, tm, tn)) gemm_tile(p.H, 1024, W, 1024, 1024, tm * 128, tn * 128, smem, epi); }
}
DI void phase_gemm_down(const Params& p, int i, unsigned char* smem) {
  EpiF32 epi{p.F, 1024};
  const bf16_t* W = p.WD + (size_t)i * 1024 * DFF;
  { int tm, tn; const int nit = (160 * 8 + gridDim.x - 1) / gridDim.x + 8; for (int i = 0; i < nit; ++i) if (tile_swz(i, 8, 160 * 8, tm, tn)) gemm_tile(p.ACT, DFF, W, DFF, DFF, tm * 128, tn * 128, smem, epi); }
}
DI void phase_gemm_win(const Params& p, int l, unsigned char* smem) {
  EpiWin epi{p.Z, p.out, l};
  { int tm, tn; const int nit = (160 * 18 + gridDim.x - 1) / gridDim.x + 8; for (int i = 0; i < nit; ++i) if (tile_swz(i, 18, 160 * 18, tm, tn)) gemm_tile(p.H, 1024, p.WIN, 1024, 1024, tm * 128, tn * 128, smem, epi); }
}
DI void phase_gemm_wout(const Params& p, unsigned char* smem) {
  EpiF32 epi{p.F, 1024};
  { int tm, tn; const int nit = (160 * 8 + gridDim.x - 1) / gridDim.x + 8; for (int i = 0; i < nit; ++i) if (tile_swz(i, 8, 160 * 8, tm, tn)) gemm_tile(p.MIX, 1024, p.WOUT, 1024, 1024, tm * 128, tn * 128, smem, epi); }
}
DI void phase_prep(const Params& p, int l, unsigned char* smem) {
  for (int t = lbid(); t < 672 + 2560; t += gridDim.x) {
    if (t < 672) prep_item(p, l, t, smem); else gla_pass_a(p, l, t - 672, smem);
  }
}
DI void phase_qkv(const Params& p, int l, unsigned char* smem) {
  EpiQm eq{p.QM, p.ROPE_M};
  EpiBf16 ekv{p.KV, 512, 1.f, 512};
  for (int t = lbid(); t < 160 + 480 + 672; t += gridDim.x) {
    if (t < 160) gla_pass_b(p, l, t);
    else if (t < 640) { const int u = t - 160, tm = u / 3, tn = u % 3; gemm_tile(p.QLAT, 256, p.WQB, 256, 256, tm * 128, tn * 128, smem, eq); }
    else { const int u = t - 640, tm = u >> 2, tn = u & 3; gemm_tile(p.CKV, 128, p.WKVB, 128, 128, tm * 128, tn * 128, smem, ekv); }
  }
}
DI void phase_mixers(const Params& p, int l, unsigned char* smem) {
  for (int t = lbid(); t < 2880; t += gridDim.x) {
    if (t < 512) mla_item(p, l, 1, t, smem);
    else if (t < 768) {
      const int u = t - 512, tm = (u & 7) + 8 * (u >> 6), rest = (u >> 3) & 7, b = rest >> 1, tn = rest & 1;
      EpiBf16 e{p.MIX + (size_t)(M_CTX + b * 4096) * 1024 + 512, 1024, 1.f / 512.f, 256};
      gemm_tile(p.TWL, 8192, p.ABTL + (size_t)b * 256 * 8192, 8192, 8192, tm * 128, tn * 128, smem, e);
    } else if (t < 1280) swa_item(p, l, 1, t - 768, smem);
    else if (t < 2304) gla_pass_c(p, l, t - 1280, smem);
    else if (t < 2432) mla_item(p, l, 0, t - 2304, smem);
    else if (t < 2560) swa_item(p, l, 0, t - 2432, smem);
    else if (t < 2624) {
      const int u = t - 2560, b = u >> 2, tm = (u >> 1) & 1, tn = u & 1;
      EpiBf16 e{p.MIX + (size_t)(b * 256) * 1024 + 512, 1024, 1.f / 128.f, 256};
      gemm_tile(p.TWC, 512, p.ABTC + (size_t)b * 256 * 512, 512, 512, tm * 128, tn * 128, smem, e);
    } else gla_pass_c(p, l, 1024 + (t - 2624), smem);
  }
}

#ifndef PROBE_DBL
#define PROBE_DBL 0
#endif
#define DBL(bit) (((PROBE_DBL) >> (bit)) & 1)
#ifndef ONLY_J
#define ONLY_J -1
#endif
#define EN(x) (ONLY_J < 0 || ONLY_J == (x))
constexpr int N_PHASES = 50;
#define MKP const PArg* kq = kp; asm volatile("" : "+s"(kq)); const Params p = make_params(*kq)
DI void run_phase(const PArg* kp, int ph, unsigned char* smem) {
  if (ph == 0) { if (EN(100)) { MKP; phase_init(p, smem); } return; }
  if (ph == 49) {
    MKP;
    EwArgs a{p.X, p.X + (size_t)M_CTX * DM, p.out + O_YP, p.out + O_YS, p.F, 3, 8, 5, 0.5f, 0, 0, 0, 0, 0};
    if (EN(101)) phase_ew(p, a);
    return;
  }
  const int l = (ph - 1) / 12, j = (ph - 1) % 12;
  switch (j) {
    case 0: if (EN(0)) {
      MKP; float* Xl = p.X + (size_t)M_CTX * DM;
      convert_layer(p, l, smem);
      if (l == 0) { EwArgs a{p.x_prompt, p.x_sample, p.X, Xl, nullptr, 0, 0, 0, 0.f, 1, 0, 1, 0, 0}; phase_ew(p, a); }
      else { EwArgs a{p.X, Xl, p.X, Xl, p.F, l - 1, 8, 5, 0.5f, 1, l, 1, 0, 0}; phase_ew(p, a); }
    } break;
    case 1: if (EN(1)) { MKP; phase_gemm_gu(p, 0, smem); if (DBL(0)) { phase_gemm_gu(p, 0, smem); } } break;
    case 2: if (EN(2)) { MKP; phase_gemm_down(p, 0, smem); if (DBL(0)) { phase_gemm_down(p, 0, smem); } } break;
    case 3: if (EN(3)) {
      MKP; float* Xl = p.X + (size_t)M_CTX * DM;
      if (l == 0) { EwArgs a{p.x_prompt, p.x_sample, p.X, Xl, p.F, l, 2, 1, 0.5f, 1, l, 4, 3, 2}; phase_ew(p, a); }
      else { EwArgs a{p.X, Xl, p.X, Xl, p.F, l, 2, 1, 0.5f, 1, l, 4, 3, 2}; phase_ew(p, a); }
    } break;
    case 4: if (EN(4)) { MKP; phase_gemm_win(p, l, smem); if (DBL(0)) { phase_gemm_win(p, l, smem); } } break;
    case 5: if (EN(5)) { MKP; phase_prep(p, l, smem); if (DBL(2)) { phase_prep(p, l, smem); } } break;
    case 6: if (EN(6)) { MKP; phase_qkv(p, l, smem); if (DBL(3)) { phase_qkv(p, l, smem); } } break;
    case 7: if (EN(7)) { MKP; phase_mixers(p, l, smem); if (DBL(1)) { phase_mixers(p, l, smem); } } break;
    case 8: if (EN(8)) { MKP; phase_gemm_wout(p, smem); if (DBL(0)) { phase_gemm_wout(p, smem); } } break;
    case 9: if (EN(9)) { MKP; float* Xl = p.X + (size_t)M_CTX * DM; EwArgs a{p.X, Xl, p.X, Xl, p.F, l, 5, 3, 1.0f, 1, l, 7, 6, 4}; phase_ew(p, a); } break;
    case 10: if (EN(10)) { MKP; phase_gemm_gu(p, 1, smem); if (DBL(0)) { phase_gemm_gu(p, 1, smem); } } break;
    case 11: if (EN(11)) { MKP; phase_gemm_down(p, 1, smem); if (DBL(0)) { phase_gemm_down(p, 1, smem); } } break;
  }
}

__global__ void __launch_bounds__(NT, 2) fwd_kernel(PArg pa, int ph_lo, int ph_hi) {
  __shared__ __attribute__((aligned(16))) unsigned char smem[SMEM_BYTES];
  const PArg* kp = (const PArg*)__builtin_amdgcn_kernarg_segment_ptr();
#if MULTI_LAUNCH
  for (int ph = ph_lo; ph < ph_hi; ++ph) run_phase(kp, ph, smem);
#else
  cg::grid_group grid = cg::this_grid();
  __shared__ uint4 xb_words;
  if (threadIdx.x == 0) xb_words = make_uint4(0u, 0u, 0u, 0u);
  __syncthreads();
  const XcdBarrier xb = xcd_barrier_post((unsigned*)(pa.ws + OFF_BAR), (volatile LAS unsigned*)&xb_words);
  for (int ph = ph_lo; ph < ph_hi; ++ph) {
    run_phase(kp, ph, smem);
    if (ph + 1 < ph_hi) { if (ph == ph_lo) grid.sync(); else xcd_barrier(xb); }
  }
#endif
}

extern "C" void kernel_launch(void* const* d_in, const int* in_sizes, int n_in, void* d_out, int out_size, void* d_ws, size_t ws_size,
                              hipStream_t stream) {
  PArg p{};
  for (int i = 0; i < 25; ++i) p.in[i] = (const float*)d_in[i];
  p.out = (float*)d_out;
  p.ws = (unsigned char*)d_ws;
  if (WS_NEED > ws_size) { fprintf(stderr, "workspace too small: need %zu have %zu\n", (size_t)WS_NEED, ws_size); return; }
#if MULTI_LAUNCH
  for (int ph = 0; ph < N_PHASES; ++ph) hipLaunchKernelGGL(fwd_kernel, dim3(512), dim3(NT), 0, stream, p, ph, ph + 1);
#else
  static int grid_blocks = 0;
  if (!grid_blocks) {
    int dev = 0, cus = 0, per_cu = 0;
    hipGetDevice(&dev);
    hipDeviceGetAttribute(&cus, hipDeviceAttributeMultiprocessorCount, dev);
    hipOccupancyMaxActiveBlocksPerMultiprocessor(&per_cu, fwd_kernel, NT, 0);
    if (per_cu > 2) per_cu = 2;
    grid_blocks = cus * per_cu;
  }
  hipMemsetAsync((unsigned char*)d_ws + OFF_BAR, 0, 16384, stream);
  int lo = 0, hi = N_PHASES;
  void* args[] = {&p, &lo, &hi};
  hipError_t e = hipLaunchCooperativeKernel((void*)fwd_kernel, dim3(grid_blocks), dim3(NT), args, 0, stream);
  if (e != hipSuccess) fprintf(stderr, "cooperative launch failed: %s (grid %d)\n", hipGetErrorString(e), grid_blocks);
#endif
}
```

Before: 10.26 ms.

## Rework GEMM tile templating, dynamic mixer scheduling, fast math, and elementwise load batching

Templatizes the GEMM tile on the M block count, giving 256-row tiles for the gate-up and input projections. The software pipeline moves from two 64-wide K stages to a single register prefetch, and MFMA issue is wrapped in s_setprio. Mixer work items are now claimed dynamically through a global atomic counter, with the long TWL GEMM items ordered first. The elementwise phase hoists its gate, norm and modulation loads, and the GLA decay uses fast __expf/__logf. The shallower prefetch may expose memory latency, larger tiles raise register pressure, and the atomic counter relies on workspace being zeroed per layer.

```diff
diff --git a/kernel.hip b/kernel.hip
--- a/kernel.hip
+++ b/kernel.hip
@@ -210,68 +210,70 @@
   __syncthreads();
 }
 
-template <class Epi>
+template <int MB, class Epi>
 DI void gemm_tile(const bf16_t* __restrict__ A, int lda, const bf16_t* __restrict__ Bt, int ldb, int K, int m0, int n0,
                   unsigned char* smem, const Epi& epi) {
+  constexpr int BMR = 64 * MB, NA = 2 * MB;
   bf16_t* sA = (bf16_t*)smem;
-  bf16_t* sB = sA + 128 * PITCH;
+  bf16_t* sB = sA + BMR * PITCH;
   const int tid = ltid(), lane = tid & 63, wid = tid >> 6, wm = wid >> 1, wn = wid & 1, l31 = lane & 31, h = lane >> 5;
-  f32x16 acc[2][2];
+  f32x16 acc[2][MB];
 #pragma unroll
   for (int a = 0; a < 2; ++a)
 #pragma unroll
-    for (int b = 0; b < 2; ++b)
+    for (int b = 0; b < MB; ++b)
 #pragma unroll
       for (int i = 0; i < 16; ++i) acc[a][b][i] = 0.f;
   const int lrow = tid >> 3, lkc = tid & 7;
-  u32x4 ra0, ra1, ra2, ra3, rb0, rb1, rb2, rb3, qa0, qa1, qa2, qa3, qb0, qb1, qb2, qb3;
   const bf16_t* Ap = A + (size_t)(m0 + lrow) * lda + lkc * 8;
   const bf16_t* Bp = Bt + (size_t)(n0 + lrow) * ldb + lkc * 8;
   const size_t sa32 = (size_t)32 * lda, sb32 = (size_t)32 * ldb;
-#define GLOADP(kk) { const bf16_t* a2 = Ap + (kk); const bf16_t* b2 = Bp + (kk); \
-    ra0 = *(const u32x4*)(a2); ra1 = *(const u32x4*)(a2 + sa32); ra2 = *(const u32x4*)(a2 + 2 * sa32); ra3 = *(const u32x4*)(a2 + 3 * sa32); \
-    rb0 = *(const u32x4*)(b2); rb1 = *(const u32x4*)(b2 + sb32); rb2 = *(const u32x4*)(b2 + 2 * sb32); rb3 = *(const u32x4*)(b2 + 3 * sb32); }
-#define GLOADQ(kk) { const bf16_t* a2 = Ap + (kk); const bf16_t* b2 = Bp + (kk); \
-    qa0 = *(const u32x4*)(a2); qa1 = *(const u32x4*)(a2 + sa32); qa2 = *(const u32x4*)(a2 + 2 * sa32); qa3 = *(const u32x4*)(a2 + 3 * sa32); \
-    qb0 = *(const u32x4*)(b2); qb1 = *(const u32x4*)(b2 + sb32); qb2 = *(const u32x4*)(b2 + 2 * sb32); qb3 = *(const u32x4*)(b2 + 3 * sb32); }
-#define GCOMPUTE() _Pragma("unroll") for (int ks = 0; ks < 4; ++ks) { \
-      bf16x8 af0 = *(const bf16x8*)(sA + (wm * 64 + l31) * PITCH + ks * 16 + h * 8); \
-      bf16x8 af1 = *(const bf16x8*)(sA + (wm * 64 + 32 + l31) * PITCH + ks * 16 + h * 8); \
-      bf16x8 bf0 = *(const bf16x8*)(sB + (wn * 64 + l31) * PITCH + ks * 16 + h * 8); \
-      bf16x8 bf1 = *(const bf16x8*)(sB + (wn * 64 + 32 + l31) * PITCH + ks * 16 + h * 8); \
-      acc[0][0] = MFMA32(bf0, af0, acc[0][0]); acc[0][1] = MFMA32(bf0, af1, acc[0][1]); \
-      acc[1][0] = MFMA32(bf1, af0, acc[1][0]); acc[1][1] = MFMA32(bf1, af1, acc[1][1]); }
   bf16_t* wA = sA + lrow * PITCH + lkc * 8;
   bf16_t* wB = sB + lrow * PITCH + lkc * 8;
-  GLOADP(0);
-  GLOADQ(64);
-  for (int k0 = 0; k0 < K; k0 += 128) {
+  u32x4 ra[NA], rb[4];
+#pragma unroll
+  for (int i = 0; i < NA; ++i) ra[i] = *(const u32x4*)(Ap + i * sa32);
+#pragma unroll
+  for (int i = 0; i < 4; ++i) rb[i] = *(const u32x4*)(Bp + i * sb32);
+  for (int k0 = 0; k0 < K; k0 += 64) {
     __syncthreads();
-    *(u32x4*)(wA) = ra0; *(u32x4*)(wA + 32 * PITCH) = ra1; *(u32x4*)(wA + 64 * PITCH) = ra2; *(u32x4*)(wA + 96 * PITCH) = ra3;
-    *(u32x4*)(wB) = rb0; *(u32x4*)(wB + 32 * PITCH) = rb1; *(u32x4*)(wB + 64 * PITCH) = rb2; *(u32x4*)(wB + 96 * PITCH) = rb3;
+#pragma unroll
+    for (int i = 0; i < NA; ++i) *(u32x4*)(wA + i * 32 * PITCH) = ra[i];
+#pragma unroll
+    for (int i = 0; i < 4; ++i) *(u32x4*)(wB + i * 32 * PITCH) = rb[i];
     __syncthreads();
-    { const int kn = (k0 + 128 < K) ? k0 + 128 : k0; GLOADP(kn); }
-    GCOMPUTE();
-    __syncthreads();
-    *(u32x4*)(wA) = qa0; *(u32x4*)(wA + 32 * PITCH) = qa1; *(u32x4*)(wA + 64 * PITCH) = qa2; *(u32x4*)(wA + 96 * PITCH) = qa3;
-    *(u32x4*)(wB) = qb0; *(u32x4*)(wB + 32 * PITCH) = qb1; *(u32x4*)(wB + 64 * PITCH) = qb2; *(u32x4*)(wB + 96 * PITCH) = qb3;
-    __syncthreads();
-    { const int kn = (k0 + 192 < K) ? k0 + 192 : k0 + 64; GLOADQ(kn); }
-    GCOMPUTE();
-  }
-#undef GLOADP
-#undef GLOADQ
-#undef GCOMPUTE
-  epi(acc, m0 + wm * 64, n0 + wn * 64, l31, h);
+    {
+      const int kn = (k0 + 64 < K) ? k0 + 64 : k0;
+#pragma unroll
+      for (int i = 0; i < NA; ++i) ra[i] = *(const u32x4*)(Ap + kn + i * sa32);
+#pragma unroll
+      for (int i = 0; i < 4; ++i) rb[i] = *(const u32x4*)(Bp + kn + i * sb32);
+    }
+#pragma unroll
+    for (int ks = 0; ks < 4; ++ks) {
+      bf16x8 af[MB], bfr[2];
+#pragma unroll
+      for (int b = 0; b < MB; ++b) af[b] = *(const bf16x8*)(sA + (wm * 32 * MB + b * 32 + l31) * PITCH + ks * 16 + h * 8);
+#pragma unroll
+      for (int b = 0; b < 2; ++b) bfr[b] = *(const bf16x8*)(sB + (wn * 64 + b * 32 + l31) * PITCH + ks * 16 + h * 8);
+      __builtin_amdgcn_s_setprio(1);
+#pragma unroll
+      for (int nb = 0; nb < 2; ++nb)
+#pragma unroll
+        for (int mb = 0; mb < MB; ++mb) acc[nb][mb] = MFMA32(bfr[nb], af[mb], acc[nb][mb]);
+      __builtin_amdgcn_s_setprio(0);
+    }
+  }
+  epi(acc, m0 + wm * 32 * MB, n0 + wn * 64, l31, h);
 }
 
 struct EpiF32 {
   float* C; int ldc;
-  DI void operator()(const f32x16 (&acc)[2][2], int mb0, int nb0, int l31, int h) const {
+  template <int MB> DI void operator()(const f32x16 (&acc)[2][MB], int mb0, int nb0, int l31, int h) const {
 #pragma unroll
     for (int nb = 0; nb < 2; ++nb)
 #pragma unroll
-      for (int mb = 0; mb < 2; ++mb) {
+      for (int mb = 0; mb < MB; ++mb) {
         float* row = C + (size_t)(mb0 + mb * 32 + l31) * ldc + nb0 + nb * 32 + 4 * h;
 #pragma unroll
         for (int g = 0; g < 4; ++g)
@@ -281,11 +283,11 @@
 };
 struct EpiBf16 {
   bf16_t* C; int ldc; float scale; int ncols;
-  DI void operator()(const f32x16 (&acc)[2][2], int mb0, int nb0, int l31, int h) const {
+  template <int MB> DI void operator()(const f32x16 (&acc)[2][MB], int mb0, int nb0, int l31, int h) const {
 #pragma unroll
     for (int nb = 0; nb < 2; ++nb)
 #pragma unroll
-      for (int mb = 0; mb < 2; ++mb) {
+      for (int mb = 0; mb < MB; ++mb) {
         const int col0 = nb0 + nb * 32 + 4 * h;
         bf16_t* row = C + (size_t)(mb0 + mb * 32 + l31) * ldc + col0;
 #pragma unroll
@@ -302,9 +304,9 @@
 };
 struct EpiGateUp {
   bf16_t* C;
-  DI void operator()(const f32x16 (&acc)[2][2], int mb0, int nb0, int l31, int h) const {
-#pragma unroll
-    for (int mb = 0; mb < 2; ++mb) {
+  template <int MB> DI void operator()(const f32x16 (&acc)[2][MB], int mb0, int nb0, int l31, int h) const {
+#pragma unroll
+    for (int mb = 0; mb < MB; ++mb) {
       bf16_t* row = C + (size_t)(mb0 + mb * 32 + l31) * DFF + (nb0 >> 1) + 4 * h;
 #pragma unroll
       for (int g = 0; g < 4; ++g) {
@@ -319,11 +321,11 @@
 };
 struct EpiWin {
   bf16_t* Z; float* out; int l;
-  DI void operator()(const f32x16 (&acc)[2][2], int mb0, int nb0, int l31, int h) const {
+  template <int MB> DI void operator()(const f32x16 (&acc)[2][MB], int mb0, int nb0, int l31, int h) const {
 #pragma unroll
     for (int nb = 0; nb < 2; ++nb)
 #pragma unroll
-      for (int mb = 0; mb < 2; ++mb) {
+      for (int mb = 0; mb < MB; ++mb) {
         const int m = mb0 + mb * 32 + l31;
         const int col0 = nb0 + nb * 32 + 4 * h;
         bf16_t* row = Z + (size_t)m * DIN + col0;
@@ -351,13 +353,13 @@
 };
 struct EpiQm {
   bf16_t* C; const float* rope_m;
-  DI void operator()(const f32x16 (&acc)[2][2], int mb0, int nb0, int l31, int h) const {
+  template <int MB> DI void operator()(const f32x16 (&acc)[2][MB], int mb0, int nb0, int l31, int h) const {
 #pragma unroll
     for (int nb = 0; nb < 2; ++nb) {
       const int cb = nb0 + nb * 32;
       const bool isrope = ((cb >> 5) % 3) == 2;
 #pragma unroll
-      for (int mb = 0; mb < 2; ++mb) {
+      for (int mb = 0; mb < MB; ++mb) {
         const int m = mb0 + mb * 32 + l31;
         float v[16];
 #pragma unroll
@@ -523,26 +525,35 @@
 };
 DI void phase_ew(const Params& p, const EwArgs& a) {
   const int lane = ltid() & 63, gw = lbid() * NW + (ltid() >> 6), gs = gridDim.x * NW;
+  const bool upd = a.F != nullptr;
   for (int r = gw; r < M_TOT; r += gs) {
     const int mi = r < M_CTX ? 0 : 1 + ((r - M_CTX) >> 12);
-    const float* xs = r < M_CTX ? a.xin_ctx + (size_t)r * DM : a.xin_lat + (size_t)(r - M_CTX) * DM;
-    float4 x[4];
-#pragma unroll
-    for (int j = 0; j < 4; ++j) x[j] = *(const float4*)(xs + lane * 4 + 256 * j);
-    if (a.F) {
-      const float* fr = a.F + (size_t)r * DM;
-      const float* gate = p.MOD + (size_t)(a.lu * 5 + mi) * 9216 + a.gate_idx * 1024;
-      const float* gp = p.g_norm + (size_t)(a.lu * 6 + a.gpost_idx) * 1024;
-      float4 f[4]; float ss = 0.f;
-#pragma unroll
-      for (int j = 0; j < 4; ++j) { f[j] = *(const float4*)(fr + lane * 4 + 256 * j); ss += f[j].x * f[j].x + f[j].y * f[j].y + f[j].z * f[j].z + f[j].w * f[j].w; }
+    const float* __restrict__ xs = r < M_CTX ? a.xin_ctx + (size_t)r * DM : a.xin_lat + (size_t)(r - M_CTX) * DM;
+    const float* __restrict__ fr = (upd ? a.F : xs - (size_t)0) + (upd ? (size_t)r * DM : 0);
+    const float* __restrict__ gate = p.MOD + (size_t)(a.lu * 5 + mi) * 9216 + a.gate_idx * 1024;
+    const float* __restrict__ gpo = p.g_norm + (size_t)(a.lu * 6 + a.gpost_idx) * 1024;
+    const float* __restrict__ sc = p.MOD + (size_t)(a.ln * 5 + mi) * 9216 + a.sc_idx * 1024;
+    const float* __restrict__ sh = p.MOD + (size_t)(a.ln * 5 + mi) * 9216 + a.sh_idx * 1024;
+    const float* __restrict__ gpr = p.g_norm + (size_t)(a.ln * 6 + a.gpre_idx) * 1024;
+    float4 x[4], f[4], g[4], q[4], s4[4], t4[4], u4[4];
+#pragma unroll
+    for (int j = 0; j < 4; ++j) {
+      const int c = lane * 4 + 256 * j;
+      x[j] = *(const float4*)(xs + c);
+      if (upd) { f[j] = *(const float4*)(fr + c); g[j] = *(const float4*)(gate + c); q[j] = *(const float4*)(gpo + c); }
+      if (a.do_norm) { s4[j] = *(const float4*)(sc + c); t4[j] = *(const float4*)(sh + c); u4[j] = *(const float4*)(gpr + c); }
+    }
+    if (upd) {
+      float ss = 0.f;
+#pragma unroll
+      for (int j = 0; j < 4; ++j) ss += f[j].x * f[j].x + f[j].y * f[j].y + f[j].z * f[j].z + f[j].w * f[j].w;
       ss = wave_sum(ss);
       const float rs = rsqrtf(ss * (1.f / 1024.f) + EPS) * a.res_w;
       float* xo = r < M_CTX ? a.xout_ctx + (size_t)r * DM : a.xout_lat + (size_t)(r - M_CTX) * DM;
 #pragma unroll
       for (int j = 0; j < 4; ++j) {
-        const float4 g = *(const float4*)(gate + lane * 4 + 256 * j), q = *(const float4*)(gp + lane * 4 + 256 * j);
-        x[j].x += g.x * (f[j].x * rs * q.x); x[j].y += g.y * (f[j].y * rs * q.y); x[j].z += g.z * (f[j].z * rs * q.z); x[j].w += g.w * (f[j].w * rs * q.w);
+        x[j].x += g[j].x * (f[j].x * rs * q[j].x); x[j].y += g[j].y * (f[j].y * rs * q[j].y);
+        x[j].z += g[j].z * (f[j].z * rs * q[j].z); x[j].w += g[j].w * (f[j].w * rs * q[j].w);
         *(float4*)(xo + lane * 4 + 256 * j) = x[j];
       }
     }
@@ -552,17 +563,13 @@
       for (int j = 0; j < 4; ++j) ss += x[j].x * x[j].x + x[j].y * x[j].y + x[j].z * x[j].z + x[j].w * x[j].w;
       ss = wave_sum(ss);
       const float rs = rsqrtf(ss * (1.f / 1024.f) + EPS);
-      const float* sc = p.MOD + (size_t)(a.ln * 5 + mi) * 9216 + a.sc_idx * 1024;
-      const float* sh = p.MOD + (size_t)(a.ln * 5 + mi) * 9216 + a.sh_idx * 1024;
-      const float* gp = p.g_norm + (size_t)(a.ln * 6 + a.gpre_idx) * 1024;
       bf16_t* hr = p.H + (size_t)r * DM;
 #pragma unroll
       for (int j = 0; j < 4; ++j) {
-        const float4 s = *(const float4*)(sc + lane * 4 + 256 * j), t = *(const float4*)(sh + lane * 4 + 256 * j), q = *(const float4*)(gp + lane * 4 + 256 * j);
-        uint2 w;
-        w.x = pack2(x[j].x * rs * q.x * (1.f + s.x) + t.x, x[j].y * rs * q.y * (1.f + s.y) + t.y);
-        w.y = pack2(x[j].z * rs * q.z * (1.f + s.z) + t.z, x[j].w * rs * q.w * (1.f + s.w) + t.w);
-        *(uint2*)(hr + lane * 4 + 256 * j) = w;
+        u32x2 w;
+        w[0] = pack2(x[j].x * rs * u4[j].x * (1.f + s4[j].x) + t4[j].x, x[j].y * rs * u4[j].y * (1.f + s4[j].y) + t4[j].y);
+        w[1] = pack2(x[j].z * rs * u4[j].z * (1.f + s4[j].z) + t4[j].z, x[j].w * rs * u4[j].w * (1.f + s4[j].w) + t4[j].w);
+        *(u32x2*)(hr + lane * 4 + 256 * j) = w;
       }
     }
   }
@@ -587,22 +594,24 @@
     return;
   }
   const bool lat = r0 >= M_CTX;
+  const bf16_t* __restrict__ Zr = p.Z; bf16_t* __restrict__ QSr = p.QS; bf16_t* __restrict__ KSr = p.KS; bf16_t* __restrict__ VSr = p.VS; const float* __restrict__ RSr = p.ROPE_S;
+#pragma unroll 4
   for (int e = tid; e < 32 * 128; e += NT) {
     const int rr = e >> 7, rem = e & 127, head = rem >> 5, half = (rem >> 4) & 1, j = rem & 15;
     const int r = r0 + rr;
-    const bf16_t* z = p.Z + (size_t)r * DIN;
+    const bf16_t* __restrict__ z = Zr + (size_t)r * DIN;
     const int d1 = head * 64 + half * 32 + j, d2 = d1 + 16;
     float x1 = bf2f(z[ZQS + d1]), x2 = bf2f(z[ZQS + d2]);
     float cs = 1.f, sn = 0.f;
-    if (lat) { const int t = (r - M_CTX) & 4095; const int pos = half ? (t & 63) : (t >> 6); cs = p.ROPE_S[(pos * 16 + j) * 2]; sn = p.ROPE_S[(pos * 16 + j) * 2 + 1]; }
-    p.QS[(size_t)r * 256 + d1] = f2bf((x1 * cs - x2 * sn) * 0.125f);
-    p.QS[(size_t)r * 256 + d2] = f2bf((x2 * cs + x1 * sn) * 0.125f);
+    if (lat) { const int t = (r - M_CTX) & 4095; const int pos = half ? (t & 63) : (t >> 6); cs = RSr[(pos * 16 + j) * 2]; sn = RSr[(pos * 16 + j) * 2 + 1]; }
+    QSr[(size_t)r * 256 + d1] = f2bf((x1 * cs - x2 * sn) * 0.125f);
+    QSr[(size_t)r * 256 + d2] = f2bf((x2 * cs + x1 * sn) * 0.125f);
     if (head < 2) {
       x1 = bf2f(z[ZKS + d1]); x2 = bf2f(z[ZKS + d2]);
-      p.KS[(size_t)r * 128 + d1] = f2bf(x1 * cs - x2 * sn);
-      p.KS[(size_t)r * 128 + d2] = f2bf(x2 * cs + x1 * sn);
-      p.VS[(size_t)r * 128 + d1] = z[ZVS + d1];
-      p.VS[(size_t)r * 128 + d2] = z[ZVS + d2];
+      KSr[(size_t)r * 128 + d1] = f2bf(x1 * cs - x2 * sn);
+      KSr[(size_t)r * 128 + d2] = f2bf(x2 * cs + x1 * sn);
+      VSr[(size_t)r * 128 + d1] = z[ZVS + d1];
+      VSr[(size_t)r * 128 + d2] = z[ZVS + d2];
     }
   }
   for (int e = tid; e < 32 * 16; e += NT) {
@@ -690,7 +699,7 @@
     float lg = bg;
 #pragma unroll
     for (int rr = 0; rr < 16; ++rr) lg += sa[i * 16 + rr] * wg[rr];
-    const float ls = -(fmaxf(-lg, 0.f) + log1pf(expf(-fabsf(lg))));
+    const float ls = fminf(lg, 0.f) - __logf(1.f + __expf(-fabsf(lg)));
     run += ls * (1.f / 16.f);
     cum[ii] = run;
   }
@@ -730,7 +739,7 @@
     for (int q = 0; q < 2; ++q) {
       const int ii = 2 * j + q, i = quarter * 16 + ii;
       const bf16_t* z = p.Z + (size_t)(row0 + i * rstep) * DIN;
-      kv[q] = bf2f(z[ZKG + head * 64 + dk]) * expf(last - cum[ii]);
+      kv[q] = bf2f(z[ZKG + head * 64 + dk]) * __expf(last - cum[ii]);
       vv[q] = bf2f(z[ZVG + head * 64 + dk]);
     }
     kw[j] = pack2(kv[0], kv[1]); vw[j] = pack2(vv[0], vv[1]);
@@ -830,7 +839,7 @@
       for (int q = 0; q < 2; ++q) {
         const int ii = 2 * j + q, i = quarter * 16 + ii;
         const bf16_t* z = p.Z + (size_t)(row0 + i * rstep) * DIN;
-        const float e = expf(cum[ii]);
+        const float e = __expf(cum[ii]);
         qd[i * PITCH + dk] = f2bf(bf2f(z[ZQG + head * 64 + dk]) * 0.125f * e);
         ki[i * PITCH + dk] = f2bf(bf2f(z[ZKG + head * 64 + dk]) / e);
         vv[q] = bf2f(z[ZVG + head * 64 + dk]);
@@ -1071,20 +1080,20 @@
 DI void phase_gemm_gu(const Params& p, int i, unsigned char* smem) {
   EpiGateUp epi{p.ACT};
   const bf16_t* W = p.WGU + (size_t)i * 5632 * 1024;
-  { int tm, tn; const int nit = (160 * 44 + gridDim.x - 1) / gridDim.x + 8; for (int i = 0; i < nit; ++i) if (tile_swz(i, 44, 160 * 44, tm, tn)) gemm_tile(p.H, 1024, W, 1024, 1024, tm * 128, tn * 128, smem, epi); }
+  { int tm, tn; const int nit = (80 * 44 + gridDim.x - 1) / gridDim.x + 8; for (int i = 0; i < nit; ++i) if (tile_swz(i, 44, 80 * 44, tm, tn)) gemm_tile<4>(p.H, 1024, W, 1024, 1024, tm * 256, tn * 128, smem, epi); }
 }
 DI void phase_gemm_down(const Params& p, int i, unsigned char* smem) {
   EpiF32 epi{p.F, 1024};
   const bf16_t* W = p.WD + (size_t)i * 1024 * DFF;
-  { int tm, tn; const int nit = (160 * 8 + gridDim.x - 1) / gridDim.x + 8; for (int i = 0; i < nit; ++i) if (tile_swz(i, 8, 160 * 8, tm, tn)) gemm_tile(p.ACT, DFF, W, DFF, DFF, tm * 128, tn * 128, smem, epi); }
+  { int tm, tn; const int nit = (160 * 8 + gridDim.x - 1) / gridDim.x + 8; for (int i = 0; i < nit; ++i) if (tile_swz(i, 8, 160 * 8, tm, tn)) gemm_tile<2>(p.ACT, DFF, W, DFF, DFF, tm * 128, tn * 128, smem, epi); }
 }
 DI void phase_gemm_win(const Params& p, int l, unsigned char* smem) {
   EpiWin epi{p.Z, p.out, l};
-  { int tm, tn; const int nit = (160 * 18 + gridDim.x - 1) / gridDim.x + 8; for (int i = 0; i < nit; ++i) if (tile_swz(i, 18, 160 * 18, tm, tn)) gemm_tile(p.H, 1024, p.WIN, 1024, 1024, tm * 128, tn * 128, smem, epi); }
+  { int tm, tn; const int nit = (80 * 18 + gridDim.x - 1) / gridDim.x + 8; for (int i = 0; i < nit; ++i) if (tile_swz(i, 18, 80 * 18, tm, tn)) gemm_tile<4>(p.H, 1024, p.WIN, 1024, 1024, tm * 256, tn * 128, smem, epi); }
 }
 DI void phase_gemm_wout(const Params& p, unsigned char* smem) {
   EpiF32 epi{p.F, 1024};
-  { int tm, tn; const int nit = (160 * 8 + gridDim.x - 1) / gridDim.x + 8; for (int i = 0; i < nit; ++i) if (tile_swz(i, 8, 160 * 8, tm, tn)) gemm_tile(p.MIX, 1024, p.WOUT, 1024, 1024, tm * 128, tn * 128, smem, epi); }
+  { int tm, tn; const int nit = (160 * 8 + gridDim.x - 1) / gridDim.x + 8; for (int i = 0; i < nit; ++i) if (tile_swz(i, 8, 160 * 8, tm, tn)) gemm_tile<2>(p.MIX, 1024, p.WOUT, 1024, 1024, tm * 128, tn * 128, smem, epi); }
 }
 DI void phase_prep(const Params& p, int l, unsigned char* smem) {
   for (int t = lbid(); t < 672 + 2560; t += gridDim.x) {
@@ -1096,25 +1105,31 @@
   EpiBf16 ekv{p.KV, 512, 1.f, 512};
   for (int t = lbid(); t < 160 + 480 + 672; t += gridDim.x) {
     if (t < 160) gla_pass_b(p, l, t);
-    else if (t < 640) { const int u = t - 160, tm = u / 3, tn = u % 3; gemm_tile(p.QLAT, 256, p.WQB, 256, 256, tm * 128, tn * 128, smem, eq); }
-    else { const int u = t - 640, tm = u >> 2, tn = u & 3; gemm_tile(p.CKV, 128, p.WKVB, 128, 128, tm * 128, tn * 128, smem, ekv); }
-  }
-}
-DI void phase_mixers(const Params& p, int l, unsigned char* smem) {
-  for (int t = lbid(); t < 2880; t += gridDim.x) {
-    if (t < 512) mla_item(p, l, 1, t, smem);
-    else if (t < 768) {
-      const int u = t - 512, tm = (u & 7) + 8 * (u >> 6), rest = (u >> 3) & 7, b = rest >> 1, tn = rest & 1;
+    else if (t < 640) { const int u = t - 160, tm = u / 3, tn = u % 3; gemm_tile<2>(p.QLAT, 256, p.WQB, 256, 256, tm * 128, tn * 128, smem, eq); }
+    else { const int u = t - 640, tm = u >> 2, tn = u & 3; gemm_tile<2>(p.CKV, 128, p.WKVB, 128, 128, tm * 128, tn * 128, smem, ekv); }
+  }
+}
+DI void phase_mixers(const Params& p, int l, unsigned char* smem, unsigned* ctr) {
+  volatile int* s_item = (volatile int*)(smem + SMEM_BYTES - 16);
+  for (;;) {
+    __syncthreads();
+    if (ltid() == 0) *s_item = (int)atomicAdd(ctr, 1u);
+    __syncthreads();
+    const int t = *s_item;
+    if (t >= 2880) break;
+    if (t < 256) {
+      const int u = t, tm = (u & 7) + 8 * (u >> 6), rest = (u >> 3) & 7, b = rest >> 1, tn = rest & 1;
       EpiBf16 e{p.MIX + (size_t)(M_CTX + b * 4096) * 1024 + 512, 1024, 1.f / 512.f, 256};
-      gemm_tile(p.TWL, 8192, p.ABTL + (size_t)b * 256 * 8192, 8192, 8192, tm * 128, tn * 128, smem, e);
-    } else if (t < 1280) swa_item(p, l, 1, t - 768, smem);
+      gemm_tile<2>(p.TWL, 8192, p.ABTL + (size_t)b * 256 * 8192, 8192, 8192, tm * 128, tn * 128, smem, e);
+    } else if (t < 768) mla_item(p, l, 1, t - 256, smem);
+    else if (t < 1280) swa_item(p, l, 1, t - 768, smem);
     else if (t < 2304) gla_pass_c(p, l, t - 1280, smem);
     else if (t < 2432) mla_item(p, l, 0, t - 2304, smem);
     else if (t < 2560) swa_item(p, l, 0, t - 2432, smem);
     else if (t < 2624) {
       const int u = t - 2560, b = u >> 2, tm = (u >> 1) & 1, tn = u & 1;
       EpiBf16 e{p.MIX + (size_t)(b * 256) * 1024 + 512, 1024, 1.f / 128.f, 256};
-      gemm_tile(p.TWC, 512, p.ABTC + (size_t)b * 256 * 512, 512, 512, tm * 128, tn * 128, smem, e);
+      gemm_tile<2>(p.TWC, 512, p.ABTC + (size_t)b * 256 * 512, 512, 512, tm * 128, tn * 128, smem, e);
     } else gla_pass_c(p, l, 1024 + (t - 2624), smem);
   }
 }
@@ -1155,7 +1170,7 @@
     case 4: if (EN(4)) { MKP; phase_gemm_win(p, l, smem); if (DBL(0)) { phase_gemm_win(p, l, smem); } } break;
     case 5: if (EN(5)) { MKP; phase_prep(p, l, smem); if (DBL(2)) { phase_prep(p, l, smem); } } break;
     case 6: if (EN(6)) { MKP; phase_qkv(p, l, smem); if (DBL(3)) { phase_qkv(p, l, smem); } } break;
-    case 7: if (EN(7)) { MKP; phase_mixers(p, l, smem); if (DBL(1)) { phase_mixers(p, l, smem); } } break;
+    case 7: if (EN(7)) { MKP; phase_mixers(p, l, smem, (unsigned*)(GAS unsigned*)(((const PArgG*)kq)->ws + OFF_BAR) + 3600 + l); } break;
     case 8: if (EN(8)) { MKP; phase_gemm_wout(p, smem); if (DBL(0)) { phase_gemm_wout(p, smem); } } break;
     case 9: if (EN(9)) { MKP; float* Xl = p.X + (size_t)M_CTX * DM; EwArgs a{p.X, Xl, p.X, Xl, p.F, l, 5, 3, 1.0f, 1, l, 7, 6, 4}; phase_ew(p, a); } break;
     case 10: if (EN(10)) { MKP; phase_gemm_gu(p, 1, smem); if (DBL(0)) { phase_gemm_gu(p, 1, smem); } } break;
```

Measured after the change: 10.01 ms. 2.4% less time.
